# Performance work log

Measured on AMD Instinct MI355X. Metric: run time of the kernel, lower is better.

## Reference

```python
"""Two layers of a bidirectional hybrid encoder trunk (Griffin-style gated parallel token mixers).

Each layer computes:
  h = RMSNorm(x)
  one combined input projection h @ w_in, whose columns are partitioned into
    A: windowed GQA (8 q heads, 2 kv heads, |i-j| <= 128, learned per-head sink logit, QK-norm + RoPE)
    B: bidirectional order-2 Hyena (v, x1, x2 after centred width-3 depthwise convs; implicit two-sided
       long filters from an FFN over sinusoidal position features times an exponential decay window,
       applied by FFT convolution with zero padding to 2L)
    C: differential attention (4 heads, two softmax maps per head, learned lambda, QK-norm + RoPE,
       per-head RMS sub-norm, dense over all keys in 128-query blocks)
    G: three per-channel sigmoid gate logits (one D_MODEL-wide gate per branch)
  each branch projected to D_MODEL, merged as sum_i sigmoid(G_i) * branch_i, then one output projection
  x = x + merged @ w_out
  x = x + SwiGLU(RMSNorm(x))
Inputs: x (BATCH, SEQ, D_MODEL) float32 plus per-layer parameters stacked along a leading DEPTH axis.
Output: (BATCH, SEQ, D_MODEL).
"""
import math
import jax
import jax.numpy as jnp
from jax import lax

D_MODEL = 1024
BATCH = 8
SEQ = 2048
DEPTH = 2

HEAD_DIM = 64
ROPE_THETA = 10000.0
RMS_EPS = 1e-6
NEG_INF = -1e30
BLOCK = 128

A_Q_HEADS = 8
A_KV_HEADS = 2
A_GROUP = A_Q_HEADS // A_KV_HEADS
WINDOW = 128
A_Q_WIDTH = A_Q_HEADS * HEAD_DIM
A_KV_WIDTH = A_KV_HEADS * HEAD_DIM

HY_WIDTH = D_MODEL // 2
HY_ORDER = 2
HY_DIRS = 2
HY_SHORT = 3
HY_BANDS = 16
HY_POS_DIM = 1 + 2 * HY_BANDS
HY_FILTER_HIDDEN = 64
HY_DECAY_TARGET = 1e-2
HY_FAST_PCT = 0.3
HY_SLOW_PCT = 1.5

C_HEADS = 4
C_WIDTH = C_HEADS * 2 * HEAD_DIM

N_BRANCH = 3
IN_SIZES = (A_Q_WIDTH, A_KV_WIDTH, A_KV_WIDTH, (HY_ORDER + 1) * HY_WIDTH, C_WIDTH, C_WIDTH, C_WIDTH, N_BRANCH * D_MODEL)
IN_COLS = sum(IN_SIZES)
IN_SPLITS = tuple(sum(IN_SIZES[:i + 1]) for i in range(len(IN_SIZES) - 1))

D_FF = -(-8 * D_MODEL // (3 * 256)) * 256


def rms_norm(x, g):
    xf = x.astype(jnp.float32)
    y = xf * lax.rsqrt(jnp.mean(xf * xf, axis=-1, keepdims=True) + RMS_EPS)
    return (y * g.astype(jnp.float32)).astype(x.dtype)


def rope_tables(seq):
    pos = jnp.arange(seq, dtype=jnp.float32)
    inv = ROPE_THETA ** (-jnp.arange(0, HEAD_DIM, 2, dtype=jnp.float32) / HEAD_DIM)
    ang = pos[:, None] * inv[None, :]
    return jnp.cos(ang), jnp.sin(ang)


def apply_rope(x, cos, sin):
    c = cos[None, :, None, :].astype(x.dtype)
    s = sin[None, :, None, :].astype(x.dtype)
    x1, x2 = jnp.split(x, 2, axis=-1)
    return jnp.concatenate([x1 * c - x2 * s, x2 * c + x1 * s], axis=-1)


def window_attention(q, k, v, sink):
    B, S = q.shape[0], q.shape[1]
    nb = S // BLOCK
    span = BLOCK + 2 * WINDOW
    qb = q.reshape(B, nb, BLOCK, A_KV_HEADS, A_GROUP, HEAD_DIM)
    pad = ((0, 0), (WINDOW, WINDOW), (0, 0), (0, 0))
    kp = jnp.pad(k, pad)
    vp = jnp.pad(v, pad)
    idx = jnp.arange(nb)[:, None] * BLOCK + jnp.arange(span)[None, :]
    kb = kp[:, idx]
    vb = vp[:, idx]
    s = jnp.einsum('bnqhgd,bnkhd->bnhgqk', qb, kb).astype(jnp.float32) / math.sqrt(HEAD_DIM)
    q_pos = jnp.arange(nb)[:, None] * BLOCK + jnp.arange(BLOCK)[None, :]
    k_pos = idx - WINDOW
    dist = k_pos[:, None, :] - q_pos[:, :, None]
    valid = (jnp.abs(dist) <= WINDOW) & (k_pos[:, None, :] >= 0) & (k_pos[:, None, :] < S)
    s = jnp.where(valid[None, :, None, None], s, NEG_INF)
    sink_b = jnp.broadcast_to(sink.astype(jnp.float32).reshape(A_KV_HEADS, A_GROUP)[None, None, :, :, None, None], s.shape[:-1] + (1,))
    p = jax.nn.softmax(jnp.concatenate([s, sink_b], axis=-1), axis=-1)[..., :-1]
    o = jnp.einsum('bnhgqk,bnkhd->bnqhgd', p.astype(v.dtype), vb)
    return o.reshape(B, S, A_Q_HEADS * HEAD_DIM)


def diff_attention(q, k, v, lam):
    B, S = q.shape[0], q.shape[1]
    nb = S // BLOCK
    qb = q.reshape(B, nb, BLOCK, C_HEADS, 2, HEAD_DIM).transpose(1, 0, 3, 4, 2, 5)
    kt = k.transpose(0, 2, 3, 1, 4)
    vt = v.transpose(0, 2, 1, 3)

    def one_block(qblk):
        s = jnp.einsum('bhcqd,bhckd->bhcqk', qblk, kt).astype(jnp.float32) / math.sqrt(HEAD_DIM)
        p = jax.nn.softmax(s, axis=-1)
        a = p[:, :, 0] - lam * p[:, :, 1]
        return jnp.einsum('bhqk,bhkd->bhqd', a.astype(v.dtype), vt)

    o = lax.map(one_block, qb)
    return o.transpose(1, 0, 3, 2, 4).reshape(B, S, C_HEADS, 2 * HEAD_DIM)


def short_conv(u, w, b):
    L = u.shape[1]
    up = jnp.pad(u, ((0, 0), (1, 1), (0, 0)))
    return up[:, :L] * w[0] + up[:, 1:L + 1] * w[1] + up[:, 2:] * w[2] + b


def hyena_filters(L, w1, b1, f1, w2, b2, f2, w3):
    f32 = jnp.float32
    pos = jnp.arange(L, dtype=f32)
    t = pos / max(L - 1, 1)
    bands = jnp.arange(1, HY_BANDS + 1, dtype=f32)
    ang = 2.0 * math.pi * pos[:, None] * bands[None, :] / L
    z = jnp.concatenate([t[:, None], jnp.cos(ang), jnp.sin(ang)], axis=-1)
    h = jnp.sin(f1.astype(f32) * (z @ w1.astype(f32) + b1.astype(f32)))
    h = jnp.sin(f2.astype(f32) * (h @ w2.astype(f32) + b2.astype(f32)))
    h = (h @ w3.astype(f32)).reshape(L, HY_ORDER, HY_DIRS, HY_WIDTH)
    min_decay = math.log(HY_DECAY_TARGET) / HY_SLOW_PCT
    max_decay = math.log(HY_DECAY_TARGET) / HY_FAST_PCT
    deltas = jnp.abs(jnp.linspace(min_decay, max_decay, HY_WIDTH, dtype=f32))
    decay = jnp.exp(-t[:, None] * deltas[None, :])
    h = h * decay[:, None, None, :]
    fwd, bwd = h[:, :, 0], h[:, :, 1]
    c = jnp.concatenate([fwd[:1] + bwd[:1], fwd[1:], jnp.zeros_like(fwd[:1]), bwd[1:][::-1]], axis=0)
    return c * lax.rsqrt(jnp.sum(c * c, axis=0, keepdims=True) + RMS_EPS)


def fft_conv(u, cf):
    L = u.shape[1]
    U = jnp.fft.rfft(u.astype(jnp.float32), n=2 * L, axis=1)
    y = jnp.fft.irfft(U * cf[None], n=2 * L, axis=1)[:, :L]
    return y.astype(u.dtype)


def hyena_branch(u, conv_w, conv_b, w1, b1, f1, w2, b2, f2, w3, hy_d):
    L = u.shape[1]
    u = short_conv(u, conv_w, conv_b)
    v, x1, x2 = jnp.split(u, 3, axis=-1)
    cf = jnp.fft.rfft(hyena_filters(L, w1, b1, f1, w2, b2, f2, w3), axis=0)
    z = x1 * (fft_conv(v, cf[:, 0]) + hy_d[0] * v)
    z = x2 * (fft_conv(z, cf[:, 1]) + hy_d[1] * z)
    return z


def setup_inputs(seed: int = 0) -> dict:
    key = jax.random.key(seed)
    ks = jax.random.split(key, 40)

    def nrm(i, shape, scale):
        return jax.random.normal(ks[i], shape, dtype=jnp.float32) * scale

    def gain(i, shape):
        return 1.0 + nrm(i, shape, 0.05)

    L = DEPTH
    return {
        'x': nrm(0, (BATCH, SEQ, D_MODEL), 1.0),
        'norm1_g': gain(1, (L, D_MODEL)),
        'w_in': nrm(2, (L, D_MODEL, IN_COLS), D_MODEL ** -0.5),
        'sink_a': nrm(3, (L, A_Q_HEADS), 0.5),
        'qn_a': gain(4, (L, HEAD_DIM)),
        'kn_a': gain(5, (L, HEAD_DIM)),
        'conv_w': nrm(6, (L, HY_SHORT, (HY_ORDER + 1) * HY_WIDTH), 0.6),
        'conv_b': nrm(7, (L, (HY_ORDER + 1) * HY_WIDTH), 0.01),
        'filt_w1': nrm(8, (L, HY_POS_DIM, HY_FILTER_HIDDEN), HY_POS_DIM ** -0.5),
        'filt_b1': nrm(9, (L, HY_FILTER_HIDDEN), 0.1),
        'filt_f1': gain(10, (L, HY_FILTER_HIDDEN)),
        'filt_w2': nrm(11, (L, HY_FILTER_HIDDEN, HY_FILTER_HIDDEN), HY_FILTER_HIDDEN ** -0.5),
        'filt_b2': nrm(12, (L, HY_FILTER_HIDDEN), 0.1),
        'filt_f2': gain(13, (L, HY_FILTER_HIDDEN)),
        'filt_w3': nrm(14, (L, HY_FILTER_HIDDEN, HY_ORDER * HY_DIRS * HY_WIDTH), HY_FILTER_HIDDEN ** -0.5),
        'hy_d': nrm(15, (L, HY_ORDER, HY_WIDTH), 0.1),
        'qn_c': gain(16, (L, HEAD_DIM)),
        'kn_c': gain(17, (L, HEAD_DIM)),
        'lam_q1': nrm(18, (L, HEAD_DIM), 0.1),
        'lam_k1': nrm(19, (L, HEAD_DIM), 0.1),
        'lam_q2': nrm(20, (L, HEAD_DIM), 0.1),
        'lam_k2': nrm(21, (L, HEAD_DIM), 0.1),
        'subln_c': gain(22, (L, 2 * HEAD_DIM)),
        'w_oa': nrm(23, (L, A_Q_WIDTH, D_MODEL), A_Q_WIDTH ** -0.5),
        'w_ob': nrm(24, (L, HY_WIDTH, D_MODEL), HY_WIDTH ** -0.5),
        'w_oc': nrm(25, (L, C_WIDTH, D_MODEL), C_WIDTH ** -0.5),
        'w_out': nrm(26, (L, D_MODEL, D_MODEL), D_MODEL ** -0.5),
        'norm2_g': gain(27, (L, D_MODEL)),
        'ffn_w1': nrm(28, (L, D_MODEL, D_FF), D_MODEL ** -0.5),
        'ffn_w3': nrm(29, (L, D_MODEL, D_FF), D_MODEL ** -0.5),
        'ffn_w2': nrm(30, (L, D_FF, D_MODEL), D_FF ** -0.5),
    }


def reference(x, norm1_g, w_in, sink_a, qn_a, kn_a, conv_w, conv_b, filt_w1, filt_b1, filt_f1, filt_w2, filt_b2, filt_f2, filt_w3, hy_d, qn_c, kn_c, lam_q1, lam_k1, lam_q2, lam_k2, subln_c, w_oa, w_ob, w_oc, w_out, norm2_g, ffn_w1, ffn_w3, ffn_w2):
    B, S = x.shape[0], x.shape[1]
    cos, sin = rope_tables(S)
    for l in range(DEPTH):
        h = rms_norm(x, norm1_g[l])
        proj = h @ w_in[l]
        qa, ka, va, hy_in, qc, kc, vc, gate_logits = jnp.split(proj, IN_SPLITS, axis=-1)

        qa = apply_rope(rms_norm(qa.reshape(B, S, A_Q_HEADS, HEAD_DIM), qn_a[l]), cos, sin)
        ka = apply_rope(rms_norm(ka.reshape(B, S, A_KV_HEADS, HEAD_DIM), kn_a[l]), cos, sin)
        va = va.reshape(B, S, A_KV_HEADS, HEAD_DIM)
        out_a = window_attention(qa, ka, va, sink_a[l])

        out_b = hyena_branch(hy_in, conv_w[l], conv_b[l], filt_w1[l], filt_b1[l], filt_f1[l], filt_w2[l], filt_b2[l], filt_f2[l], filt_w3[l], hy_d[l])

        lambda_init = 0.8 - 0.6 * math.exp(-0.3 * l)
        lam = (jnp.exp(jnp.sum(lam_q1[l].astype(jnp.float32) * lam_k1[l].astype(jnp.float32)))
               - jnp.exp(jnp.sum(lam_q2[l].astype(jnp.float32) * lam_k2[l].astype(jnp.float32)))
               + lambda_init)
        qc = apply_rope(rms_norm(qc.reshape(B, S, 2 * C_HEADS, HEAD_DIM), qn_c[l]), cos, sin).reshape(B, S, C_HEADS, 2, HEAD_DIM)
        kc = apply_rope(rms_norm(kc.reshape(B, S, 2 * C_HEADS, HEAD_DIM), kn_c[l]), cos, sin).reshape(B, S, C_HEADS, 2, HEAD_DIM)
        vc = vc.reshape(B, S, C_HEADS, 2 * HEAD_DIM)
        out_c = diff_attention(qc, kc, vc, lam)
        out_c = (rms_norm(out_c, subln_c[l]) * (1.0 - lambda_init)).reshape(B, S, C_WIDTH)

        g = jax.nn.sigmoid(gate_logits.astype(jnp.float32)).reshape(B, S, N_BRANCH, D_MODEL).astype(x.dtype)
        merged = (g[:, :, 0] * (out_a @ w_oa[l])
                  + g[:, :, 1] * (out_b @ w_ob[l])
                  + g[:, :, 2] * (out_c @ w_oc[l]))
        x = x + merged @ w_out[l]

        h2 = rms_norm(x, norm2_g[l])
        x = x + (jax.nn.silu(h2 @ ffn_w1[l]) * (h2 @ ffn_w3[l])) @ ffn_w2[l]
    return x
```

## Files before the change

### kernel.hip

```cpp
#include <hip/hip_runtime.h>
#include <hip/hip_cooperative_groups.h>
#include <cstdint>
#include <cstdio>
namespace cg = cooperative_groups;

#define LAS __attribute__((address_space(3)))
typedef unsigned short bf16_t;
typedef short bf16x8 __attribute__((ext_vector_type(8)));
typedef short s16x4 __attribute__((ext_vector_type(4)));
typedef float f32x2 __attribute__((ext_vector_type(2)));
typedef float f32x4 __attribute__((ext_vector_type(4)));
typedef float f32x16 __attribute__((ext_vector_type(16)));
typedef unsigned u32x2 __attribute__((ext_vector_type(2)));
typedef unsigned u32x4 __attribute__((ext_vector_type(4)));
typedef __bf16 bf16x2_t __attribute__((ext_vector_type(2)));

constexpr int DM = 1024, NBATCH = 8, SEQ = 2048, MTOK = NBATCH * SEQ, DEPTH = 2;
constexpr int INC = 6912, NMAIN = 3840, DFF = 2816;
constexpr float RMS_EPS = 1e-6f;
constexpr float LOG2E = 1.4426950408889634f;
constexpr float QSCALE = 0.125f * LOG2E;
constexpr int NTHREADS = 512;
constexpr int LDS_BYTES = 147456;

constexpr size_t MiB = 1u << 20;
constexpr size_t WS_CTL = 0;
constexpr size_t CTL_ROWSSA = 0;
constexpr size_t CTL_ROWSSB = 128 * 1024;
constexpr size_t CTL_COS = 256 * 1024;
constexpr size_t CTL_SIN = 512 * 1024;
constexpr size_t CTL_LAM = 768 * 1024;
constexpr size_t CTL_TW = 768 * 1024 + 256;
constexpr size_t CTL_H2 = 1 * MiB;
constexpr size_t CTL_BAR = 2 * MiB;
constexpr size_t CTL_BAR_BYTES = 40960;
constexpr int LDS_BARST = LDS_BYTES - 64;
constexpr size_t WS_W = 4 * MiB;
constexpr size_t W_IN = WS_W;
constexpr size_t W_OA = W_IN + (size_t)INC * DM * 2;
constexpr size_t W_OUT = W_OA + 3 * (size_t)DM * 512 * 2;
constexpr size_t W_13 = W_OUT + (size_t)DM * DM * 2;
constexpr size_t W_2 = W_13 + (size_t)2 * DFF * DM * 2;
constexpr size_t WS_XB = 39 * MiB;
constexpr size_t WS_QA = 71 * MiB;
constexpr size_t WS_OB = 87 * MiB;
constexpr size_t WS_QC = 103 * MiB;
constexpr size_t WS_G = 119 * MiB;
constexpr size_t G_KA = WS_G, G_VA = WS_G + 4 * MiB, G_HY = WS_G + 8 * MiB, G_KC = WS_G + 56 * MiB, G_VC = WS_G + 72 * MiB;
constexpr size_t WS_S = 207 * MiB;
constexpr size_t WS_XB8 = 239 * MiB;
constexpr size_t CTL_FCTA = 3 * MiB + 512 * 1024;
constexpr size_t WS_ROWSSA = 2 * MiB + 512 * 1024;
constexpr size_t WS_ROWSSB = 3 * MiB;
constexpr size_t WS_END = 255 * MiB + 512 * 1024;
constexpr size_t CTL_CS = 3 * MiB + 768 * 1024;
constexpr size_t CS_IN = CTL_CS, CS_G = CTL_CS + 16384, CS_13 = CTL_CS + 32768;
constexpr int CTLW_XQCNT = 8192;
constexpr size_t WS_XSLOT = 255 * MiB;
constexpr int CTLW_W13MAX = 4096 + 256;
constexpr int CTLW_GWMAX = 4096;
static_assert(W_2 + (size_t)DM * DFF * 2 <= WS_XB, "weights fit");

struct Params {
    const float* in[31];
    float* out;
    unsigned char* ws;
    int lo, hi, coop, pad;
};
enum { I_X = 0, I_N1G, I_WIN, I_SINK, I_QNA, I_KNA, I_CONVW, I_CONVB, I_FW1, I_FB1, I_FF1, I_FW2, I_FB2, I_FF2, I_FW3, I_HYD, I_QNC, I_KNC, I_LQ1, I_LK1, I_LQ2, I_LK2, I_SUBLN,
       I_WOA, I_WOB, I_WOC, I_WOUT, I_N2G, I_FFW1, I_FFW3, I_FFW2 };

__device__ __forceinline__ unsigned pk2(float lo, float hi) { f32x2 v = {lo, hi}; bf16x2_t b = __builtin_convertvector(v, bf16x2_t); return __builtin_bit_cast(unsigned, b); }
__device__ __forceinline__ float bf2f(unsigned short b) { return __uint_as_float(((unsigned)b) << 16); }
__device__ __forceinline__ float bflo(unsigned w) { return __uint_as_float(w << 16); }
__device__ __forceinline__ float bfhi(unsigned w) { return __uint_as_float(w & 0xffff0000u); }
__device__ __forceinline__ unsigned short f2bf(float f) { return (unsigned short)(pk2(f, 0.f) & 0xffffu); }
__device__ __forceinline__ size_t opaque_zero() { unsigned z = 0; asm volatile("" : "+s"(z)); return (size_t)z; }
__device__ __forceinline__ float wave_sum(float v) {
#pragma unroll
    for (int o = 1; o < 64; o <<= 1) v += __shfl_xor(v, o);
    return v;
}
__device__ __forceinline__ void rows_rstd8(const float* rowss, int row0, float (&rs)[8]) {
    f32x4 q[8];
#pragma unroll
    for (int k = 0; k < 8; ++k) q[k] = *(const f32x4*)(rowss + (size_t)(row0 + (k >> 2) * 128 + (k & 3) * 16) * 4);
#pragma unroll
    for (int k = 0; k < 8; ++k) rs[k] = rsqrtf(((q[k][0] + q[k][1]) + (q[k][2] + q[k][3])) * (1.f / DM) + RMS_EPS);
}
__device__ __forceinline__ void rows_rstd8_lds(LAS const float* p, int fr, float (&rs)[8]) {
    f32x4 q[8];
#pragma unroll
    for (int k = 0; k < 8; ++k) q[k] = *(LAS const f32x4*)(p + (k >> 2) * 256 + ((k & 3) * 16 + fr) * 4);
#pragma unroll
    for (int k = 0; k < 8; ++k) rs[k] = rsqrtf(((q[k][0] + q[k][1]) + (q[k][2] + q[k][3])) * (1.f / DM) + RMS_EPS);
}
__device__ __forceinline__ int crow(int r, int hi) { return (r & 3) + 8 * (r >> 2) + 4 * hi; }

namespace pg8 {
constexpr int BM = 256, BK = 64, HALF = 128, HTB = HALF * BK * 2, STAGE_BYTES = 8 * HTB, NXCD = 8, WGM = 8;
constexpr int CS_OFF = STAGE_BYTES + 4096 + 8192;
constexpr int RS_OFF = STAGE_BYTES + 4096;
__host__ __device__ __forceinline__ int lds_byte(int r, int c) { const int st = (r >> 4) * 2 + (c >> 5), rr = r & 15, cc = c & 31, ob = rr * 64 + cc * 2; return st * 1024 + (ob ^ (((ob >> 9) & 1) << 5)); }
__host__ __device__ __forceinline__ void stage_rc(int b, int& R, int& C) { const int st = b / 1024, sb = b % 1024, swz = sb ^ (((sb >> 9) & 1) << 5); R = (st >> 1) * 16 + swz / 64; C = (st & 1) * 32 + (swz % 64) / 2; }
__host__ __device__ __forceinline__ int perm32(int rho) { const int n = rho >> 4, i = rho & 15; return 8 * (i >> 2) + 4 * n + (i & 3); }

struct Unit { int pm, pn, sub, half; };
struct Gemm { const bf16_t* A; const bf16_t* Bt; int M, N, K; size_t sA, sB; };

struct StaticOrder {
    int nM, nN, nwg, G, c;
    __host__ __device__ void init(int M, int N, int G_, int c_) { nM = M / BM; nN = N / BM; nwg = nM * nN; G = G_; c = c_; }
    __host__ __device__ void map(int L, Unit& u) const {
        int wgid = L; { const int q = nwg / NXCD, r = nwg % NXCD, xcd = wgid % NXCD, off = wgid / NXCD; wgid = (xcd < r ? xcd * (q + 1) : r * (q + 1) + (xcd - r) * q) + off; }
        const int nig = WGM * nN, gid = wgid / nig, fm = gid * WGM, gsz = (nM - fm) < WGM ? (nM - fm) : WGM;
        u.pm = fm + ((wgid % nig) % gsz); u.pn = (wgid % nig) / gsz; u.sub = 0; u.half = 0;
    }
    __host__ __device__ bool next(int i, Unit& u) const {
        const long L = (long)i * G + c; if (L >= nwg) return false;
        map((int)L, u); return true;
    }
};
struct TailSplitOrder {
    StaticOrder S; int full, rem;
    __device__ __forceinline__ void init(int M, int N, int G_, int c_) { S.init(M, N, G_, c_); full = (S.nwg / G_) * G_; rem = S.nwg - full; }
    __device__ __forceinline__ bool next(int i, Unit& u) const {
        const long L = (long)i * S.G + S.c;
        if (2 * rem != S.G || L < full) return S.next(i, u);
        if (i != full / S.G) return false;
        S.map(full + (S.c >> 1), u); u.half = 1 + (S.c & 1); return true;
    }
};
struct ChainOrder3 {
    StaticOrder S;
    __device__ __forceinline__ bool next(int i, Unit& u) const { const int q = i / 3; if (!S.next(q, u)) return false; u.sub = i - 3 * q; return true; }
};

typedef f32x4 Acc[2][2][4][2];
typedef int i32x4v __attribute__((ext_vector_type(4)));

template <class Epi, class Sched, bool ALIGN_EPI, bool SP2, bool ZERO, bool HALF_OK = false, bool I8 = false>
__device__ __forceinline__ void gemm_phase(LAS unsigned char* lds, const int tid, const Gemm g, const Sched& S, Epi& E, Acc& acc) {
    const int wid = __builtin_amdgcn_readfirstlane(tid >> 6), lane = tid & 63, wr = wid >> 2, wc = wid & 3, fr = lane & 15, fq = lane >> 4;
    constexpr int ES = I8 ? 1 : 2;
    const int K = g.K, nt = K * ES / (BK * 2);
    unsigned voffA[2], voffB[2];
#pragma unroll
    for (int i = 0; i < 2; ++i) { int R, C; stage_rc(tid * 16 + i * 8192, R, C); const int Rb = Epi::PERM ? ((R & ~31) + perm32(R & 31)) : R;
        voffA[i] = (unsigned)(R * K * ES + C * 2); voffB[i] = (unsigned)(Rb * K * ES + C * 2); }
    const size_t kstep = (size_t)(BK * 2);
    const size_t hstep = (size_t)HALF * K * ES;
    const size_t tstep = 2 * hstep;
    const unsigned ldsw = (unsigned)wid * 1024u;
    const int aoff = lds_byte(wr * 64 + fr, fq * 8), boff = lds_byte(wc * 32 + fr, fq * 8);
#define PG8_SA(b, h) (((b) * 2 + (h)) * HTB)
#define PG8_SB(b, h) ((4 + (b) * 2 + (h)) * HTB)
#define PG8_STAGE(bufoff, gbase, voff) do { _Pragma("unroll") for (int _i = 0; _i < 2; ++_i) \
        __builtin_amdgcn_global_load_lds((const unsigned*)((const char*)(gbase) + (voff)[_i]), (LAS unsigned*)(lds + (bufoff) + ldsw + _i * 8192), 16, 0, 0); } while (0)
#define PG8_LDA(dst, b, h) do { _Pragma("unroll") for (int m = 0; m < 4; ++m) _Pragma("unroll") for (int k = 0; k < 2; ++k) dst[m][k] = *(const LAS bf16x8*)(lds + PG8_SA(b, h) + aoff + m * 2048 + k * 1024); } while (0)
#define PG8_LDB(dst, b, h) do { _Pragma("unroll") for (int n = 0; n < 2; ++n) _Pragma("unroll") for (int k = 0; k < 2; ++k) dst[n][k] = *(const LAS bf16x8*)(lds + PG8_SB(b, h) + boff + n * 2048 + k * 1024); } while (0)
#define PG8_MMA(ai, bj, At, Bt) do { __builtin_amdgcn_s_setprio(1); _Pragma("unroll") for (int m = 0; m < 4; ++m) _Pragma("unroll") for (int n = 0; n < 2; ++n) { \
        _Pragma("unroll") for (int k = 0; k < 2; ++k) { \
        if constexpr (I8) acc[ai][bj][m][n] = __builtin_bit_cast(f32x4, __builtin_amdgcn_mfma_i32_16x16x64_i8(__builtin_bit_cast(i32x4v, Bt[n][k]), __builtin_bit_cast(i32x4v, At[m][k]), __builtin_bit_cast(i32x4v, acc[ai][bj][m][n]), 0, 0, 0)); \
        else acc[ai][bj][m][n] = __builtin_amdgcn_mfma_f32_16x16x32_bf16(Bt[n][k], At[m][k], acc[ai][bj][m][n], 0, 0, 0); } } \
        __builtin_amdgcn_s_setprio(0); } while (0)
#define PG8_WAIT_V(n) asm volatile("s_waitcnt vmcnt(" #n ")" ::: "memory")
#define PG8_WAIT_L(n) asm volatile("s_waitcnt lgkmcnt(" #n ")" ::: "memory")
#define PG8_BAR __builtin_amdgcn_s_barrier()
#define PG8_SCHED __builtin_amdgcn_sched_barrier(0)
#define PG8_ZERO_ACC() do { _Pragma("unroll") for (int a = 0; a < 2; ++a) _Pragma("unroll") for (int b = 0; b < 2; ++b) _Pragma("unroll") for (int m = 0; m < 4; ++m) _Pragma("unroll") for (int n = 0; n < 2; ++n) acc[a][b][m][n] = (f32x4){0.f, 0.f, 0.f, 0.f}; } while (0)
#define PG8_RS_LOAD(un, par) do { if constexpr (Epi::RS_LDS) { if (wc == 0) { _Pragma("unroll") for (int _a = 0; _a < 2; ++_a) \
        __builtin_amdgcn_global_load_lds((const unsigned*)(E.rowss + (size_t)((un).pm * 256 + _a * 128 + wr * 64 + lane) * 4), (LAS unsigned*)(lds + RS_OFF + (par) * 4096 + wr * 2048 + _a * 1024), 16, 0, 0); } } } while (0)
#define PG8_CS_LOAD(un, par) do { if constexpr (Epi::CS_LDS) { if (wid == 1) \
        __builtin_amdgcn_global_load_lds((const unsigned*)(E.cs_ptr(un) + 4 * lane), (LAS unsigned*)(lds + CS_OFF + (par) * 1024), 16, 0, 0); } } while (0)
    Unit cur, nxt; int ui = 0;
    if (!S.next(0, cur)) return;
    if (ZERO) PG8_ZERO_ACC();
    PG8_RS_LOAD(cur, 0); PG8_CS_LOAD(cur, 0);
    bf16x8 At[4][2], B0[2][2], B1[2][2];
    const char* cA = (const char*)g.A + (size_t)cur.sub * g.sA + (size_t)cur.pm * tstep; const char* cB = (const char*)g.Bt + (size_t)cur.sub * g.sB + (size_t)cur.pn * tstep;
    if constexpr (SP2) {
        PG8_STAGE(PG8_SB(0, 0), cB, voffB); PG8_STAGE(PG8_SB(0, 1), cB + hstep, voffB); PG8_STAGE(PG8_SA(0, 0), cA, voffA); PG8_STAGE(PG8_SA(0, 1), cA + hstep, voffA);
        if (wr == 1) PG8_BAR;
        PG8_WAIT_V(2); PG8_BAR;
        PG8_STAGE(PG8_SB(1, 0), cB + kstep, voffB); PG8_STAGE(PG8_SA(1, 0), cA + kstep, voffA); PG8_STAGE(PG8_SB(1, 1), cB + hstep + kstep, voffB);
        PG8_WAIT_V(6); PG8_BAR;
    } else {
        PG8_STAGE(PG8_SB(0, 0), cB, voffB); PG8_STAGE(PG8_SA(0, 0), cA, voffA); PG8_STAGE(PG8_SB(0, 1), cB + hstep, voffB); PG8_STAGE(PG8_SA(0, 1), cA + hstep, voffA);
        if (wr == 1) PG8_BAR;
        PG8_WAIT_V(4); PG8_BAR;
        PG8_STAGE(PG8_SB(1, 0), cB + kstep, voffB); PG8_STAGE(PG8_SA(1, 0), cA + kstep, voffA); PG8_STAGE(PG8_SB(1, 1), cB + hstep + kstep, voffB);
        PG8_WAIT_V(6); PG8_BAR;
    }
    for (;;) {
        const bool has_next = S.next(ui + 1, nxt);
        const char* nA = has_next ? (const char*)g.A + (size_t)nxt.sub * g.sA + (size_t)nxt.pm * tstep : cA; const char* nB = has_next ? (const char*)g.Bt + (size_t)nxt.sub * g.sB + (size_t)nxt.pn * tstep : cB;
        const bool do0 = !HALF_OK || cur.half != 2, do1 = !HALF_OK || cur.half != 1;
#pragma unroll 1
        for (int t = 0; t < nt; t += 2) {
            const bool last = (t == nt - 2);
            const char* a1 = cA + (size_t)(t + 1) * kstep;
            const char* a2 = last ? nA : cA + (size_t)(t + 2) * kstep; const char* b2 = last ? nB : cB + (size_t)(t + 2) * kstep;
            const char* a3 = a2 + kstep; const char* b3 = b2 + kstep;
            if constexpr (SP2) {
            PG8_LDB(B0, 0, 0); PG8_LDB(B1, 0, 1); PG8_SCHED; if (do0) PG8_LDA(At, 0, 0); PG8_STAGE(PG8_SA(1, 1), a1 + hstep, voffA);
            PG8_WAIT_V(8); PG8_WAIT_L(0); PG8_BAR; if (do0) { PG8_MMA(0, 0, At, B0); PG8_MMA(0, 1, At, B1); } PG8_BAR; PG8_SCHED;
            if (do1) PG8_LDA(At, 0, 1); PG8_STAGE(PG8_SB(0, 0), b2, voffB); PG8_STAGE(PG8_SB(0, 1), b2 + hstep, voffB); PG8_STAGE(PG8_SA(0, 0), a2, voffA);
            PG8_WAIT_V(8); PG8_WAIT_L(0); PG8_BAR; if (do1) { PG8_MMA(1, 0, At, B0); PG8_MMA(1, 1, At, B1); } PG8_BAR; PG8_SCHED;
            PG8_LDB(B0, 1, 0); PG8_LDB(B1, 1, 1); PG8_SCHED; if (do0) PG8_LDA(At, 1, 0); PG8_STAGE(PG8_SA(0, 1), a2 + hstep, voffA);
            PG8_WAIT_V(8); PG8_WAIT_L(0); PG8_BAR; if (do0) { PG8_MMA(0, 0, At, B0); PG8_MMA(0, 1, At, B1); } PG8_BAR; PG8_SCHED;
            if (do1) PG8_LDA(At, 1, 1); PG8_STAGE(PG8_SB(1, 0), b3, voffB); PG8_STAGE(PG8_SB(1, 1), b3 + hstep, voffB); PG8_STAGE(PG8_SA(1, 0), a3, voffA);
            PG8_WAIT_V(8); PG8_WAIT_L(0); PG8_BAR; if (do1) { PG8_MMA(1, 0, At, B0); PG8_MMA(1, 1, At, B1); } PG8_BAR; PG8_SCHED;
            } else {
            PG8_LDB(B0, 0, 0); PG8_SCHED; PG8_LDA(At, 0, 0); PG8_STAGE(PG8_SA(1, 1), a1 + hstep, voffA);
            PG8_WAIT_L(8); PG8_BAR; PG8_WAIT_L(0); PG8_MMA(0, 0, At, B0); PG8_BAR; PG8_SCHED;
            PG8_LDB(B1, 0, 1); PG8_STAGE(PG8_SB(0, 0), b2, voffB);
            PG8_BAR; PG8_WAIT_L(0); PG8_MMA(0, 1, At, B1); PG8_BAR;
            PG8_LDA(At, 0, 1); PG8_STAGE(PG8_SA(0, 0), a2, voffA);
            PG8_BAR; PG8_WAIT_L(0); PG8_MMA(1, 0, At, B0); PG8_BAR; PG8_SCHED;
            PG8_STAGE(PG8_SB(0, 1), b2 + hstep, voffB);
            PG8_WAIT_V(6); PG8_BAR; PG8_MMA(1, 1, At, B1); PG8_BAR;
            PG8_LDB(B0, 1, 0); PG8_SCHED; PG8_LDA(At, 1, 0); PG8_STAGE(PG8_SA(0, 1), a2 + hstep, voffA);
            PG8_WAIT_L(8); PG8_BAR; PG8_WAIT_L(0); PG8_MMA(0, 0, At, B0); PG8_BAR; PG8_SCHED;
            PG8_LDB(B1, 1, 1); PG8_STAGE(PG8_SB(1, 0), b3, voffB);
            PG8_BAR; PG8_WAIT_L(0); PG8_MMA(0, 1, At, B1); PG8_BAR;
            PG8_LDA(At, 1, 1); PG8_STAGE(PG8_SA(1, 0), a3, voffA);
            PG8_BAR; PG8_WAIT_L(0); PG8_MMA(1, 0, At, B0); PG8_BAR; PG8_SCHED;
            PG8_STAGE(PG8_SB(1, 1), b3 + hstep, voffB);
            PG8_WAIT_V(6); PG8_BAR; PG8_MMA(1, 1, At, B1); PG8_BAR;
            }
        }
        if constexpr (ALIGN_EPI) { if (wr == 0) PG8_BAR; }
        if constexpr (Epi::RS_LDS) E.rsl = (LAS const float*)(lds + RS_OFF + (ui & 1) * 4096 + wr * 2048);
        if constexpr (Epi::CS_LDS) E.csl = (LAS const float*)(lds + CS_OFF + (ui & 1) * 1024);
        const bool keep = E(acc, cur, wr, wc, fr, fq);
        if (!has_next) break;
        if (!keep) PG8_ZERO_ACC();
        cur = nxt; cA = nA; cB = nB; ++ui;
        PG8_RS_LOAD(cur, ui & 1); PG8_CS_LOAD(cur, ui & 1);
        if constexpr (ALIGN_EPI) { if (wr == 1) PG8_BAR; }
    }
    PG8_WAIT_V(0);
    if constexpr (!ALIGN_EPI) { if (wr == 0) PG8_BAR; }
    PG8_BAR;
#undef PG8_SA
#undef PG8_SB
#undef PG8_STAGE
#undef PG8_LDA
#undef PG8_LDB
#undef PG8_MMA
#undef PG8_WAIT_V
#undef PG8_WAIT_L
#undef PG8_BAR
#undef PG8_SCHED
#undef PG8_ZERO_ACC
#undef PG8_RS_LOAD
#undef PG8_CS_LOAD
}
}

#define XB_TMO      128
#define XB_XCNT(j)  (256  + 64 * (j))
#define XB_XSUB(j)  (1280 + 64 * (j))
#define XB_XGEN(j)  (2304 + 64 * (j))
#define XB_TOP      3328
#define XB_TOPGEN   3392
#define XCD_BAR_WORDS 3456
#define XB_SPIN_CAP (1u << 18)
__device__ __forceinline__ unsigned xb_ld(unsigned* p)              { return __hip_atomic_load(p, __ATOMIC_RELAXED, __HIP_MEMORY_SCOPE_AGENT); }
__device__ __forceinline__ unsigned xb_add(unsigned* p, unsigned v) { return __hip_atomic_fetch_add(p, v, __ATOMIC_RELAXED, __HIP_MEMORY_SCOPE_AGENT); }
__device__ __forceinline__ unsigned xb_xcc_id() { return (unsigned)__builtin_amdgcn_s_getreg((3 << 11) | 20) & 0xFu; }
#define XB_SPIN(cond, bar) do { unsigned _sp = 0; while (cond) { __builtin_amdgcn_s_sleep(1); \
    if ((++_sp & 255u) == 0u) { if (xb_ld(&(bar)[XB_TMO])) break; if (_sp > XB_SPIN_CAP) { atomicAdd(&(bar)[XB_TMO], 1u); break; } } } } while (0)
__device__ __forceinline__ unsigned q8(float t) { return __builtin_bit_cast(unsigned, __builtin_amdgcn_fmed3f(t, -127.f, 127.f) + 12582912.f); }
struct EpiInProj {
    static constexpr bool PERM = true, RS_LDS = true, CS_LDS = false;
    LAS const float* rsl;
    const float* rowss; const unsigned* csT; const unsigned* gp;
    bf16_t *QA, *KA, *VA, *QC, *KC, *VC, *HY;
    __device__ __forceinline__ bool operator()(pg8::Acc& acc, const pg8::Unit& u, int wr, int wc, int fr, int fq) const {
        const int g = 4 * u.pn + wc;
        int kind, ld, hd, gty = 0; bf16_t* dst;
        if (g < 8)       { kind = 2; dst = QA; ld = 512; hd = g; gty = 0; }
        else if (g < 10) { kind = 1; dst = KA; ld = 128; hd = g - 8; gty = 1; }
        else if (g < 12) { kind = 0; dst = VA; ld = 128; hd = g - 10; }
        else if (g < 20) { kind = 2; dst = QC; ld = 512; hd = g - 12; gty = 2; }
        else if (g < 28) { kind = 1; dst = KC; ld = 512; hd = g - 20; gty = 3; }
        else if (g < 36) { kind = 0; dst = VC; ld = 512; hd = g - 28; }
        else             { kind = 0; dst = HY; ld = 1536; hd = g - 36; }
        const int col0 = 64 * hd + 8 * fq;
        const float qs = (kind == 2) ? QSCALE : 1.f;
        float rs8[8]; rows_rstd8_lds(rsl, fr, rs8);
        const int rowb = u.pm * 256 + wr * 64 + fr;
        if (kind == 0) {
#pragma unroll
            for (int ai = 0; ai < 2; ++ai)
#pragma unroll
                for (int m = 0; m < 4; ++m) {
                    const int row = rowb + ai * 128 + m * 16;
                    const float rstd = rs8[ai * 4 + m];
                    const f32x4 a0 = acc[ai][0][m][0] * rstd, a1 = acc[ai][0][m][1] * rstd, b0 = acc[ai][1][m][0] * rstd, b1 = acc[ai][1][m][1] * rstd;
                    u32x4 wa, wb;
                    wa.x = pk2(a0[0], a0[1]); wa.y = pk2(a0[2], a0[3]); wa.z = pk2(a1[0], a1[1]); wa.w = pk2(a1[2], a1[3]);
                    wb.x = pk2(b0[0], b0[1]); wb.y = pk2(b0[2], b0[3]); wb.z = pk2(b1[0], b1[1]); wb.w = pk2(b1[2], b1[3]);
                    if (g >= 36) {
                        bf16_t* rp = dst + ((size_t)(8 * hd + fq) * MTOK + row) * 8;
                        *(u32x4*)rp = wa; *(u32x4*)(rp + (size_t)4 * MTOK * 8) = wb;
                    } else {
                        bf16_t* rp = dst + (size_t)row * ld + col0;
                        *(u32x4*)rp = wa; *(u32x4*)(rp + 32) = wb;
                    }
                }
        } else {
            const u32x4 gq0 = *(const u32x4*)(gp + gty * 32 + 8 * fq), gq1 = *(const u32x4*)(gp + gty * 32 + 8 * fq + 4);
            u32x4 cs[2][2];
            { const unsigned* cp = csT + (rowb & (SEQ - 1)) * 32 + 8 * fq; cs[0][0] = *(const u32x4*)cp; cs[0][1] = *(const u32x4*)(cp + 4); }
#pragma unroll
            for (int it = 0; it < 8; ++it) {
                const int ai = it >> 2, m = it & 3;
                const int row = rowb + ai * 128 + m * 16;
                if (it + 1 < 8) { const int nrow = rowb + ((it + 1) >> 2) * 128 + ((it + 1) & 3) * 16; const unsigned* cp = csT + (nrow & (SEQ - 1)) * 32 + 8 * fq;
                    cs[(it + 1) & 1][0] = *(const u32x4*)cp; cs[(it + 1) & 1][1] = *(const u32x4*)(cp + 4); }
                const float rstd = rs8[it];
                float ss = 0.f;
#pragma unroll
                for (int n = 0; n < 2; ++n)
#pragma unroll
                    for (int i = 0; i < 4; ++i) { const float x = acc[ai][0][m][n][i], y = acc[ai][1][m][n][i]; ss += x * x + y * y; }
                ss += __shfl_xor(ss, 16); ss += __shfl_xor(ss, 32);
                const float f = rstd * rsqrtf(ss * rstd * rstd * (1.f / 64.f) + RMS_EPS) * qs;
                u32x4 wa, wb;
#pragma unroll
                for (int n = 0; n < 2; ++n) {
                    const u32x4 gq = n ? gq1 : gq0, cq = cs[it & 1][n];
                    float ra[4], rb[4];
#pragma unroll
                    for (int i = 0; i < 4; ++i) {
                        const float ga = (float)__builtin_bit_cast(_Float16, (unsigned short)(gq[i] & 0xffffu)), gb = (float)__builtin_bit_cast(_Float16, (unsigned short)(gq[i] >> 16));
                        const float c = (float)__builtin_bit_cast(_Float16, (unsigned short)(cq[i] & 0xffffu)), sn = (float)__builtin_bit_cast(_Float16, (unsigned short)(cq[i] >> 16));
                        const float x = acc[ai][0][m][n][i] * (f * ga), y = acc[ai][1][m][n][i] * (f * gb);
                        ra[i] = x * c - y * sn; rb[i] = y * c + x * sn;
                    }
                    if (n == 0) { wa.x = pk2(ra[0], ra[1]); wa.y = pk2(ra[2], ra[3]); wb.x = pk2(rb[0], rb[1]); wb.y = pk2(rb[2], rb[3]); }
                    else        { wa.z = pk2(ra[0], ra[1]); wa.w = pk2(ra[2], ra[3]); wb.z = pk2(rb[0], rb[1]); wb.w = pk2(rb[2], rb[3]); }
                }
                bf16_t* rp = dst + (size_t)row * ld + col0;
                *(u32x4*)rp = wa; *(u32x4*)(rp + 32) = wb;
                asm volatile("" ::: "memory");
            }
        }
        return false;
    }
};

#ifndef MERGE_PD
#define MERGE_PD 2
#endif
__device__ __forceinline__ unsigned gate_q(float a) {
    const float t = __builtin_amdgcn_fmed3f(__builtin_fmaf(__builtin_amdgcn_exp2f(a), 1.f / 255.f, 1.f / 255.f), 0.f, 1.f);
    return __builtin_bit_cast(unsigned, __builtin_amdgcn_rcpf(t) + 8388608.f);
}
__device__ __forceinline__ unsigned pack_b0(unsigned u0, unsigned u1, unsigned u2, unsigned u3) {
    return __builtin_amdgcn_perm(__builtin_amdgcn_perm(u3, u2, 0x0c0c0400u), __builtin_amdgcn_perm(u1, u0, 0x0c0c0400u), 0x05040100u);
}
struct EpiGate {
    static constexpr bool PERM = true, RS_LDS = true, CS_LDS = true;
    LAS const float* rsl; LAS const float* csl;
    int tid; const float* rowss; const float* cs; u32x4* scr0;
    __device__ __forceinline__ const float* cs_ptr(const pg8::Unit& u) const { return cs + u.sub * DM + u.pn * 256; }
    __device__ __forceinline__ bool operator()(pg8::Acc& acc, const pg8::Unit& u, int wr, int wc, int fr, int fq) const {
        u32x4* scr = scr0 + ((size_t)(u.pm * 4 + u.pn) * 3 + u.sub) * 8 * 512 + tid;
        float rs8[8];
#pragma unroll
        for (int k = 0; k < 8; ++k) rs8[k] = rsl[(k >> 2) * 256 + ((k & 3) * 16 + fr) * 4];
        f32x4 cq[2][2];
#pragma unroll
        for (int bj = 0; bj < 2; ++bj)
#pragma unroll
            for (int n = 0; n < 2; ++n) cq[bj][n] = *(const LAS f32x4*)(csl + bj * 128 + wc * 32 + 8 * fq + 4 * n) * (-LOG2E);
#pragma unroll
        for (int ai = 0; ai < 2; ++ai)
#pragma unroll
            for (int m = 0; m < 4; ++m) {
                const float rs = rs8[ai * 4 + m];
                unsigned pw[4];
#pragma unroll
                for (int bj = 0; bj < 2; ++bj) {
                    const pg8::i32x4v i0 = __builtin_bit_cast(pg8::i32x4v, acc[ai][bj][m][0]), i1 = __builtin_bit_cast(pg8::i32x4v, acc[ai][bj][m][1]);
                    const f32x4 v0 = (f32x4){(float)i0[0], (float)i0[1], (float)i0[2], (float)i0[3]} * cq[bj][0], v1 = (f32x4){(float)i1[0], (float)i1[1], (float)i1[2], (float)i1[3]} * cq[bj][1];
                    pw[bj * 2] = pack_b0(gate_q(v0[0] * rs), gate_q(v0[1] * rs), gate_q(v0[2] * rs), gate_q(v0[3] * rs));
                    pw[bj * 2 + 1] = pack_b0(gate_q(v1[0] * rs), gate_q(v1[1] * rs), gate_q(v1[2] * rs), gate_q(v1[3] * rs));
                }
                u32x4 w; w.x = pw[0]; w.y = pw[1]; w.z = pw[2]; w.w = pw[3];
                scr[(size_t)(ai * 4 + m) * 512] = w;
            }
        return false;
    }
};
__device__ __forceinline__ float ub(unsigned w, int k) { return (float)((w >> (8 * k)) & 0xffu); }
struct EpiMerge {
    static constexpr bool PERM = true, RS_LDS = false, CS_LDS = false;
    static constexpr int PD = MERGE_PD;
    int tid; const u32x4* scr0; bf16_t* merged;
    __device__ __forceinline__ bool operator()(pg8::Acc& acc, const pg8::Unit& u, int wr, int wc, int fr, int fq) const {
        const int sub = u.sub;
        const u32x4* sa_p = scr0 + ((size_t)(u.pm * 4 + u.pn) * 3 + sub) * 8 * 512 + tid;
        u32x4 wa[8], wb[8];
#pragma unroll
        for (int it = 0; it < PD; ++it) { wa[it] = sa_p[(size_t)it * 512]; if (sub < 2) wb[it] = sa_p[(size_t)(8 + it) * 512]; }
#pragma unroll
        for (int it = 0; it < 8; ++it) {
            const int ai = it >> 2, m = it & 3;
            const int row = u.pm * 256 + ai * 128 + wr * 64 + m * 16 + fr;
            if (it + PD < 8) { wa[it + PD] = sa_p[(size_t)(it + PD) * 512]; if (sub < 2) wb[it + PD] = sa_p[(size_t)(8 + it + PD) * 512]; }
#pragma unroll
            for (int bj = 0; bj < 2; ++bj) {
                f32x4& v0 = acc[ai][bj][m][0]; f32x4& v1 = acc[ai][bj][m][1];
                const unsigned a0 = bj ? wa[it].z : wa[it].x, a1 = bj ? wa[it].w : wa[it].y;
                if (sub < 2) {
                    const unsigned b0 = bj ? wb[it].z : wb[it].x, b1 = bj ? wb[it].w : wb[it].y;
#pragma unroll
                    for (int i = 0; i < 4; ++i) { v0[i] *= ub(a0, i) * __builtin_amdgcn_rcpf(ub(b0, i)); v1[i] *= ub(a1, i) * __builtin_amdgcn_rcpf(ub(b1, i)); }
                } else {
                    constexpr float C = 1.f / 255.f;
                    u32x4 w; w.x = pk2(v0[0] * (ub(a0, 0) * C), v0[1] * (ub(a0, 1) * C)); w.y = pk2(v0[2] * (ub(a0, 2) * C), v0[3] * (ub(a0, 3) * C));
                    w.z = pk2(v1[0] * (ub(a1, 0) * C), v1[1] * (ub(a1, 1) * C)); w.w = pk2(v1[2] * (ub(a1, 2) * C), v1[3] * (ub(a1, 3) * C));
                    *(u32x4*)(merged + (size_t)row * DM + u.pn * 256 + bj * 128 + wc * 32 + 8 * fq) = w;
                }
            }
            asm volatile("" ::: "memory");
        }
        return sub < 2;
    }
};

template <bool FINAL> struct EpiResid {
    static constexpr bool PERM = true, RS_LDS = false, CS_LDS = false;
    bf16_t* xb; float* xout; float* rowss; bool dry; LAS float* red; int tid;
    unsigned char* xq; float* fct; unsigned long long* xslot; unsigned* xcnt; unsigned* bar; unsigned want;
    __device__ __forceinline__ bool operator()(pg8::Acc& acc, const pg8::Unit& u, int wr, int wc, int fr, int fq) const {
        if (dry) return false;
        const bool qz = !FINAL && xq != nullptr;
#pragma unroll
        for (int ai = 0; ai < 2; ++ai)
#pragma unroll
            for (int m = 0; m < 4; ++m) {
                const int row = u.pm * 256 + ai * 128 + wr * 64 + m * 16 + fr;
                float ss = 0.f, am = 0.f;
#pragma unroll
                for (int bj = 0; bj < 2; ++bj) {
                    const size_t off = (size_t)row * DM + u.pn * 256 + bj * 128 + wc * 32 + 8 * fq;
                    const u32x4 xo = *(const u32x4*)(xb + off);
                    const f32x4 a0 = acc[ai][bj][m][0], a1 = acc[ai][bj][m][1];
                    float xn[8] = {bflo(xo.x) + a0[0], bfhi(xo.x) + a0[1], bflo(xo.y) + a0[2], bfhi(xo.y) + a0[3], bflo(xo.z) + a1[0], bfhi(xo.z) + a1[1], bflo(xo.w) + a1[2], bfhi(xo.w) + a1[3]};
                    if (FINAL) {
                        *(f32x4*)(xout + off) = (f32x4){xn[0], xn[1], xn[2], xn[3]}; *(f32x4*)(xout + off + 4) = (f32x4){xn[4], xn[5], xn[6], xn[7]};
                    } else {
                        u32x4 w; w.x = pk2(xn[0], xn[1]); w.y = pk2(xn[2], xn[3]); w.z = pk2(xn[4], xn[5]); w.w = pk2(xn[6], xn[7]);
                        *(u32x4*)(xb + off) = w;
                        const float r[8] = {bflo(w.x), bfhi(w.x), bflo(w.y), bfhi(w.y), bflo(w.z), bfhi(w.z), bflo(w.w), bfhi(w.w)};
#pragma unroll
                        for (int i = 0; i < 8; ++i) { ss += r[i] * r[i]; am = fmaxf(am, fabsf(r[i])); }
                        acc[ai][bj][m][0] = (f32x4){r[0], r[1], r[2], r[3]}; acc[ai][bj][m][1] = (f32x4){r[4], r[5], r[6], r[7]};
                    }
                }
                if (!FINAL) { ss += __shfl_xor(ss, 16); ss += __shfl_xor(ss, 32); am = fmaxf(am, __shfl_xor(am, 16)); am = fmaxf(am, __shfl_xor(am, 32));
                    if (fq == 0) { const int rl = ai * 128 + wr * 64 + m * 16 + fr; red[rl * 4 + wc] = ss; red[1024 + rl * 4 + wc] = am; } }
            }
        if (!FINAL) {
            asm volatile("s_waitcnt lgkmcnt(0)" ::: "memory"); __builtin_amdgcn_s_barrier(); asm volatile("" ::: "memory");
            if (tid < 256) { const f32x4 p = *(const LAS f32x4*)(red + tid * 4); const float st = (p[0] + p[1]) + (p[2] + p[3]);
                rowss[(size_t)(u.pm * 256 + tid) * 4 + u.pn] = st;
                if (qz) { const f32x4 a = *(const LAS f32x4*)(red + 1024 + tid * 4); const float at = fmaxf(fmaxf(a[0], a[1]), fmaxf(a[2], a[3]));
                    __hip_atomic_store(xslot + (size_t)(u.pm * 256 + tid) * 4 + u.pn, ((unsigned long long)__builtin_bit_cast(unsigned, at) << 32) | __builtin_bit_cast(unsigned, st), __ATOMIC_RELAXED, __HIP_MEMORY_SCOPE_AGENT); } }
            if (qz) {
                asm volatile("s_waitcnt vmcnt(0)" ::: "memory");
                if (tid < 256 && (tid & 63) == 0) (void)xb_add(xcnt + 16 * u.pm, 1u);
                if (tid == 0) XB_SPIN(xb_ld(xcnt + 16 * u.pm) < want, bar);
                asm volatile("s_waitcnt vmcnt(0) lgkmcnt(0)" ::: "memory"); __builtin_amdgcn_s_barrier(); asm volatile("" ::: "memory");
                if (tid < 256) {
                    const unsigned long long* sl = xslot + (size_t)(u.pm * 256 + tid) * 4; float st[4], at[4];
#pragma unroll
                    for (int t = 0; t < 4; ++t) { const unsigned long long w = __hip_atomic_load(sl + t, __ATOMIC_RELAXED, __HIP_MEMORY_SCOPE_AGENT); st[t] = __builtin_bit_cast(float, (unsigned)w); at[t] = __builtin_bit_cast(float, (unsigned)(w >> 32)); }
                    const float amax = fmaxf(fmaxf(at[0], at[1]), fmaxf(at[2], at[3]));
                    red[2048 + tid] = amax > 0.f ? 127.f / amax : 0.f;
                    if (u.pn == 0) *(f32x4*)(fct + (size_t)(u.pm * 256 + tid) * 4) = (f32x4){rsqrtf(((st[0] + st[1]) + (st[2] + st[3])) * (1.f / DM) + RMS_EPS) * amax * (1.f / 127.f), 0.f, 0.f, 0.f};
                }
                asm volatile("s_waitcnt lgkmcnt(0)" ::: "memory"); __builtin_amdgcn_s_barrier(); asm volatile("" ::: "memory");
#pragma unroll
                for (int ai = 0; ai < 2; ++ai)
#pragma unroll
                    for (int m = 0; m < 4; ++m) {
                        const int rl = ai * 128 + wr * 64 + m * 16 + fr; const float sc = red[2048 + rl];
#pragma unroll
                        for (int bj = 0; bj < 2; ++bj) {
                            const f32x4 v0 = acc[ai][bj][m][0] * sc, v1 = acc[ai][bj][m][1] * sc;
                            *(u32x2*)(xq + (size_t)(u.pm * 256 + rl) * DM + u.pn * 256 + bj * 128 + wc * 32 + 8 * fq) = (u32x2){pack_b0(q8(v0[0]), q8(v0[1]), q8(v0[2]), q8(v0[3])), pack_b0(q8(v1[0]), q8(v1[1]), q8(v1[2]), q8(v1[3]))};
                        }
                    }
            }
            asm volatile("s_waitcnt lgkmcnt(0)" ::: "memory"); __builtin_amdgcn_s_barrier(); asm volatile("" ::: "memory");
        }
        return false;
    }
};

struct EpiSwiGLU {
    static constexpr bool PERM = true, RS_LDS = true, CS_LDS = true;
    LAS const float* rsl; LAS const float* csl;
    const float* rowss; const float* cs; bf16_t* act; bool dry;
    __device__ __forceinline__ const float* cs_ptr(const pg8::Unit& u) const { return cs + u.pn * 256; }
    __device__ __forceinline__ bool operator()(pg8::Acc& acc, const pg8::Unit& u, int wr, int wc, int fr, int fq) const {
        if (dry) return false;
        float rs8[8];
#pragma unroll
        for (int k = 0; k < 8; ++k) rs8[k] = rsl[(k >> 2) * 256 + ((k & 3) * 16 + fr) * 4];
        f32x4 cq[2][2];
#pragma unroll
        for (int bj = 0; bj < 2; ++bj)
#pragma unroll
            for (int n = 0; n < 2; ++n) cq[bj][n] = *(const LAS f32x4*)(csl + bj * 128 + wc * 32 + 8 * fq + 4 * n);
#pragma unroll
        for (int ai = 0; ai < 2; ++ai) {
            if (u.half == 2 - ai) continue;
#pragma unroll
            for (int m = 0; m < 4; ++m) {
                const int row = u.pm * 256 + ai * 128 + wr * 64 + m * 16 + fr;
                const float rstd = rs8[ai * 4 + m];
                float o[8];
#pragma unroll
                for (int n = 0; n < 2; ++n) {
                    const pg8::i32x4v ia = __builtin_bit_cast(pg8::i32x4v, acc[ai][0][m][n]), ib = __builtin_bit_cast(pg8::i32x4v, acc[ai][1][m][n]);
#pragma unroll
                    for (int i = 0; i < 4; ++i) {
                        const float a = (float)ia[i] * (rstd * cq[0][n][i]), b = (float)ib[i] * (rstd * cq[1][n][i]);
                        o[4 * n + i] = a * __builtin_amdgcn_rcpf(1.f + __builtin_amdgcn_exp2f(-a * LOG2E)) * b;
                    }
                }
                u32x4 w; w.x = pk2(o[0], o[1]); w.y = pk2(o[2], o[3]); w.z = pk2(o[4], o[5]); w.w = pk2(o[6], o[7]);
                *(u32x4*)(act + (size_t)row * DFF + u.pn * 128 + wc * 32 + 8 * fq) = w;
            }
        }
        return false;
    }
};

struct XcdBarrier { unsigned* bar; unsigned x; volatile LAS unsigned* st; };
__device__ __forceinline__ XcdBarrier xcd_barrier_post(unsigned* bar, volatile LAS unsigned* st) {
    XcdBarrier b; b.bar = bar; b.x = xb_xcc_id(); b.st = st;
    if (threadIdx.x == 0) (void)xb_add(&bar[XB_XCNT(b.x)], 1u);
    return b;
}
__device__ __forceinline__ void xcd_barrier_complete(unsigned* bar, unsigned x, unsigned& nloc, unsigned& nx) {
    const unsigned G = gridDim.x * gridDim.y * gridDim.z;
    unsigned sum, cnt, mine, sp = 0u;
    for (;;) {
        sum = 0u; cnt = 0u; mine = 0u;
#pragma unroll
        for (unsigned j = 0; j < 16; ++j) { const unsigned c = xb_ld(&bar[XB_XCNT(j)]); sum += c; cnt += (c > 0u) ? 1u : 0u; mine = (j == x) ? c : mine; }
        if (sum == G) break;
        __builtin_amdgcn_s_sleep(1);
        if ((++sp & 255u) == 0u) { if (xb_ld(&bar[XB_TMO])) break; if (sp > XB_SPIN_CAP) { atomicAdd(&bar[XB_TMO], 1u); break; } }
    }
    nloc = mine > 0u ? mine : 1u; nx = cnt > 0u ? cnt : 1u;
}
__device__ __forceinline__ void xcd_barrier(const XcdBarrier& b) {
    asm volatile("s_waitcnt vmcnt(0)" ::: "memory");
    __syncthreads();
    if (threadIdx.x == 0) {
        unsigned* bar = b.bar;
        __builtin_amdgcn_s_waitcnt(0);
        unsigned nloc = b.st[0], nx = b.st[1];
        if (nloc == 0u) { xcd_barrier_complete(bar, b.x, nloc, nx); b.st[0] = nloc; b.st[1] = nx; }
        const unsigned old = xb_add(&bar[XB_XSUB(b.x)], 1u);
        const unsigned gen = old / nloc;
        if (old + 1u == (gen + 1u) * nloc) {
            __builtin_amdgcn_fence(__ATOMIC_RELEASE, "agent");
            asm volatile("s_waitcnt vmcnt(0)" ::: "memory");
            const unsigned og = xb_add(&bar[XB_TOP], 1u);
            const unsigned tg = og / nx;
            if (og + 1u == (tg + 1u) * nx) xb_add(&bar[XB_TOPGEN], 1u);
            else XB_SPIN(xb_ld(&bar[XB_TOPGEN]) == tg, bar);
            __builtin_amdgcn_fence(__ATOMIC_ACQUIRE, "agent");
            xb_add(&bar[XB_XGEN(b.x)], 1u);
            asm volatile("s_waitcnt vmcnt(0)" ::: "memory");
        } else {
            XB_SPIN(xb_ld(&bar[XB_XGEN(b.x)]) == gen, bar);
            __builtin_amdgcn_fence(__ATOMIC_ACQUIRE, "agent");
            asm volatile("s_waitcnt vmcnt(0)" ::: "memory");
        }
    }
    __syncthreads();
}

#define FUSE_XQ(F) ((F).G == (MTOK / 256) * (DM / 256))
struct Frame {
    LAS unsigned char* lds;
    int tid, lane, wave, G, bid;
    bool dry;
    const Params* P;
};

template <bool WANTMAX = false>
__device__ __forceinline__ float transpose_item(const float* W, int N, int k0, int n0, bf16_t* WT, int K, int drow_lo, int drow_hi, const float* gain, LAS float* scr, int lane) {
    float mx = 0.f;
#pragma unroll
    for (int h = 0; h < 2; ++h) {
        f32x4 v[8];
#pragma unroll
        for (int i = 0; i < 8; ++i) { const int kk = 4 * (8 * h + i) + (lane >> 4); v[i] = __builtin_nontemporal_load((const f32x4*)(W + (size_t)(k0 + kk) * N + n0 + 4 * (lane & 15))); }
#pragma unroll
        for (int i = 0; i < 8; ++i) { const int kk = 4 * (8 * h + i) + (lane >> 4); f32x4 w = v[i]; if (gain) w = w * gain[k0 + kk];
            if (WANTMAX) mx = fmaxf(mx, fmaxf(fmaxf(fabsf(w[0]), fabsf(w[1])), fmaxf(fabsf(w[2]), fabsf(w[3]))));
            LAS float* d = scr + kk * 65 + 4 * (lane & 15); d[0] = w[0]; d[1] = w[1]; d[2] = w[2]; d[3] = w[3]; }
    }
    asm volatile("s_waitcnt lgkmcnt(0)" ::: "memory");
    const int c = lane & 7;
#pragma unroll
    for (int j = 0; j < 8; ++j) { const int n = (lane >> 3) + 8 * j; const LAS float* s = scr + (8 * c) * 65 + n;
        u32x4 o; o.x = pk2(s[0 * 65], s[1 * 65]); o.y = pk2(s[2 * 65], s[3 * 65]); o.z = pk2(s[4 * 65], s[5 * 65]); o.w = pk2(s[6 * 65], s[7 * 65]);
        const int drow = (n < 32) ? drow_lo + n : drow_hi + n - 32;
        *(u32x4*)(WT + (size_t)drow * K + k0 + 8 * c) = o; }
    asm volatile("s_waitcnt lgkmcnt(0)" ::: "memory");
    return mx;
}
__device__ __forceinline__ float absmax_item(const float* W, int N, int k0, int n0, const float* gain, int lane) {
    float mx = 0.f;
#pragma unroll
    for (int h = 0; h < 2; ++h) {
        f32x4 v[8];
#pragma unroll
        for (int i = 0; i < 8; ++i) { const int kk = 4 * (8 * h + i) + (lane >> 4); v[i] = *(const f32x4*)(W + (size_t)(k0 + kk) * N + n0 + 4 * (lane & 15)); }
#pragma unroll
        for (int i = 0; i < 8; ++i) { const int kk = 4 * (8 * h + i) + (lane >> 4); const float g = fabsf(gain[k0 + kk]);
            mx = fmaxf(mx, g * fmaxf(fmaxf(fabsf(v[i][0]), fabsf(v[i][1])), fmaxf(fabsf(v[i][2]), fabsf(v[i][3])))); }
    }
#pragma unroll
    for (int o = 32; o > 0; o >>= 1) mx = fmaxf(mx, __shfl_xor(mx, o));
    return mx;
}
__device__ __forceinline__ void transpose_item_i8(const float* W, int N, int k0, int n0, unsigned char* WT8, int K, int drow0, const float* gain, float scale, LAS float* scr, int lane) {
#pragma unroll
    for (int h = 0; h < 2; ++h) {
        f32x4 v[8];
#pragma unroll
        for (int i = 0; i < 8; ++i) { const int kk = 4 * (8 * h + i) + (lane >> 4); v[i] = __builtin_nontemporal_load((const f32x4*)(W + (size_t)(k0 + kk) * N + n0 + 4 * (lane & 15))); }
#pragma unroll
        for (int i = 0; i < 8; ++i) { const int kk = 4 * (8 * h + i) + (lane >> 4); const f32x4 w = v[i] * (gain[k0 + kk] * scale);
            LAS float* d = scr + kk * 65 + 4 * (lane & 15); d[0] = w[0]; d[1] = w[1]; d[2] = w[2]; d[3] = w[3]; }
    }
    asm volatile("s_waitcnt lgkmcnt(0)" ::: "memory");
    const int c = lane & 7;
#pragma unroll
    for (int j = 0; j < 8; ++j) { const int n = (lane >> 3) + 8 * j; const LAS float* s = scr + (8 * c) * 65 + n;
        const unsigned lo = pack_b0(q8(s[0 * 65]), q8(s[1 * 65]), q8(s[2 * 65]), q8(s[3 * 65])), hi = pack_b0(q8(s[4 * 65]), q8(s[5 * 65]), q8(s[6 * 65]), q8(s[7 * 65]));
        *(u32x2*)(WT8 + (size_t)(drow0 + n) * K + k0 + 8 * c) = (u32x2){lo, hi}; }
    asm volatile("s_waitcnt lgkmcnt(0)" ::: "memory");
}
__device__ __forceinline__ void colgroup_i8(const Frame& F, const float* W, int N, int n0, unsigned char* WT8, int drow_lo, int drow_hi, const float* gain, float* cscale) {
    LAS float* scr = (LAS float*)(F.lds + F.wave * 16640);
    LAS float* cmx = (LAS float*)(F.lds + 8 * 16640);
    const int lane = F.lane, wave = F.wave;
    float cm[4] = {0.f, 0.f, 0.f, 0.f};
#pragma unroll 1
    for (int b = 0; b < 2; ++b) { const int k0 = 64 * (2 * wave + b);
#pragma unroll
        for (int h = 0; h < 2; ++h) {
            f32x4 v[8];
#pragma unroll
            for (int i = 0; i < 8; ++i) { const int kk = 4 * (8 * h + i) + (lane >> 4); v[i] = *(const f32x4*)(W + (size_t)(k0 + kk) * N + n0 + 4 * (lane & 15)); }
#pragma unroll
            for (int i = 0; i < 8; ++i) { const int kk = 4 * (8 * h + i) + (lane >> 4); const float g = fabsf(gain[k0 + kk]);
#pragma unroll
                for (int j = 0; j < 4; ++j) cm[j] = fmaxf(cm[j], g * fabsf(v[i][j])); }
        }
    }
#pragma unroll
    for (int j = 0; j < 4; ++j) { cm[j] = fmaxf(cm[j], __shfl_xor(cm[j], 16)); cm[j] = fmaxf(cm[j], __shfl_xor(cm[j], 32)); }
    if (lane < 16) *(LAS f32x4*)(cmx + wave * 64 + 4 * lane) = (f32x4){cm[0], cm[1], cm[2], cm[3]};
    asm volatile("s_waitcnt lgkmcnt(0)" ::: "memory"); __syncthreads();
    f32x4 mxv = *(const LAS f32x4*)(cmx + 4 * (lane & 15));
#pragma unroll
    for (int w = 1; w < 8; ++w) { const f32x4 t = *(const LAS f32x4*)(cmx + w * 64 + 4 * (lane & 15)); mxv = (f32x4){fmaxf(mxv[0], t[0]), fmaxf(mxv[1], t[1]), fmaxf(mxv[2], t[2]), fmaxf(mxv[3], t[3])}; }
    float sc[4];
#pragma unroll
    for (int j = 0; j < 4; ++j) sc[j] = mxv[j] > 0.f ? 127.f / mxv[j] : 0.f;
    if (wave == 0 && lane < 16) {
#pragma unroll
        for (int j = 0; j < 4; ++j) { const int n = 4 * lane + j; cscale[n < 32 ? drow_lo + n : drow_hi + n - 32] = mxv[j] * (1.f / 127.f); } }
#pragma unroll 1
    for (int b = 0; b < 2; ++b) { const int k0 = 64 * (2 * wave + b);
#pragma unroll
        for (int h = 0; h < 2; ++h) {
            f32x4 v[8];
#pragma unroll
            for (int i = 0; i < 8; ++i) { const int kk = 4 * (8 * h + i) + (lane >> 4); v[i] = __builtin_nontemporal_load((const f32x4*)(W + (size_t)(k0 + kk) * N + n0 + 4 * (lane & 15))); }
#pragma unroll
            for (int i = 0; i < 8; ++i) { const int kk = 4 * (8 * h + i) + (lane >> 4); const float g = gain[k0 + kk];
                LAS float* d = scr + kk * 65 + 4 * (lane & 15); d[0] = v[i][0] * (g * sc[0]); d[1] = v[i][1] * (g * sc[1]); d[2] = v[i][2] * (g * sc[2]); d[3] = v[i][3] * (g * sc[3]); }
        }
        asm volatile("s_waitcnt lgkmcnt(0)" ::: "memory");
        const int c = lane & 7;
#pragma unroll
        for (int j = 0; j < 8; ++j) { const int n = (lane >> 3) + 8 * j; const LAS float* s = scr + (8 * c) * 65 + n;
            const unsigned lo = pack_b0(q8(s[0 * 65]), q8(s[1 * 65]), q8(s[2 * 65]), q8(s[3 * 65])), hi = pack_b0(q8(s[4 * 65]), q8(s[5 * 65]), q8(s[6 * 65]), q8(s[7 * 65]));
            *(u32x2*)(WT8 + (size_t)(n < 32 ? drow_lo + n : drow_hi + n - 32) * DM + k0 + 8 * c) = (u32x2){lo, hi}; }
        asm volatile("s_waitcnt lgkmcnt(0)" ::: "memory");
    }
    __syncthreads();
}
__device__ __forceinline__ int inproj_base(int g) {
    if (g < 8) return 64 * g;
    if (g < 10) return 512 + 64 * (g - 8);
    if (g < 12) return 640 + 64 * (g - 10);
    if (g < 20) return 2304 + 64 * (g - 12);
    if (g < 28) return 2816 + 64 * (g - 20);
    if (g < 36) return 3328 + 64 * (g - 28);
    return 768 + 64 * (g - 36);
}
__device__ __forceinline__ void p0_weights(const Frame& F, int l) {
    const Params& P = *F.P;
    LAS float* scr = (LAS float*)(F.lds + F.wave * 16640);
    const int gw = F.bid * 8 + F.wave, NGW = F.G * 8;
    unsigned char* ws = P.ws + opaque_zero();
    const float* w_in = P.in[I_WIN] + (size_t)l * DM * INC;
    const float* n1g = P.in[I_N1G] + l * DM; const float* n2g = P.in[I_N2G] + l * DM;
    constexpr int NCG = 48 + 88;
    for (int it = F.G - 1 - F.bid; it < NCG; it += F.G) {
        if (it < 48) colgroup_i8(F, w_in, INC, NMAIN + 64 * it, ws + W_IN + (size_t)NMAIN * DM * 2, 64 * it, 64 * it + 32, n1g, (float*)(ws + CS_G));
        else { const int r = it - 48, which = r / 44, c = 64 * (r % 44), d0 = 256 * (c >> 7) + 128 * which + (c & 127);
            colgroup_i8(F, P.in[which ? I_FFW3 : I_FFW1] + (size_t)l * DM * DFF, DFF, c, ws + W_13, d0, d0 + 32, n2g, (float*)(ws + CS_13)); }
    }
    constexpr int N1 = 60 * 16, N2 = 0, N3 = 3 * 128, N4 = 256, N5 = 0, N6 = 44 * 16;
    constexpr int NIT = N1 + N2 + N3 + N4 + N5 + N6;
    const int nfree = F.G - NCG, pw0 = nfree > 0 ? gw : gw, pstride = nfree > 0 ? nfree * 8 : NGW;
    if (nfree > 0 && F.bid >= nfree) return;
    for (int it = pw0; it < NIT; it += pstride) {
        int r = it;
        if (r < N1) { const int g = r / 16, kb = r % 16; const int d0 = 256 * (g >> 2) + 32 * (g & 3);
            transpose_item(w_in, INC, 64 * kb, inproj_base(g), (bf16_t*)(ws + W_IN), DM, d0, d0 + 128, n1g, scr, F.lane); continue; }
        r -= N1;
        r -= N2;
        if (r < N3) { const int w = r / 128, q = r % 128, cb = q / 8, kb = q % 8;
            const float* src = P.in[I_WOA + w] + (size_t)l * 512 * DM;
            transpose_item(src, DM, 64 * kb, 64 * cb, (bf16_t*)(ws + W_OA) + (size_t)w * DM * 512, 512, 64 * cb, 64 * cb + 32, nullptr, scr, F.lane); continue; }
        r -= N3;
        if (r < N4) { const int cb = r / 16, kb = r % 16;
            transpose_item(P.in[I_WOUT] + (size_t)l * DM * DM, DM, 64 * kb, 64 * cb, (bf16_t*)(ws + W_OUT), DM, 64 * cb, 64 * cb + 32, nullptr, scr, F.lane); continue; }
        r -= N4;
        r -= N5;
        { const int cb = r / 44, kb = r % 44;
            transpose_item(P.in[I_FFW2] + (size_t)l * DFF * DM, DM, 64 * kb, 64 * cb, (bf16_t*)(ws + W_2), DFF, 64 * cb, 64 * cb + 32, nullptr, scr, F.lane); }
    }
}
__device__ __forceinline__ void p0_misc(const Frame& F) {
    const Params& P = *F.P;
    unsigned char* ws = P.ws + opaque_zero();
    const int gw = F.bid * 8 + F.wave, NGW = F.G * 8, lane = F.lane;
    const int gt = F.bid * NTHREADS + F.tid, NGT = F.G * NTHREADS;
    float* rowssA = (float*)(ws + WS_ROWSSA);
    const float* x = P.in[I_X]; bf16_t* xb = (bf16_t*)(ws + WS_XB);
    for (int m = gw; m < MTOK; m += NGW) {
        const f32x4* xr = (const f32x4*)(x + (size_t)m * DM) + lane;
        float s = 0.f; f32x4 v[4];
#pragma unroll
        for (int j = 0; j < 4; ++j) { v[j] = __builtin_nontemporal_load(xr + 64 * j); s += v[j][0] * v[j][0] + v[j][1] * v[j][1] + v[j][2] * v[j][2] + v[j][3] * v[j][3]; }
        s = wave_sum(s);
        u32x2* o = (u32x2*)(xb + (size_t)m * DM) + lane;
        float mx = 0.f; u32x2 wv[4];
#pragma unroll
        for (int j = 0; j < 4; ++j) { u32x2 w; w.x = pk2(v[j][0], v[j][1]); w.y = pk2(v[j][2], v[j][3]); o[64 * j] = w; wv[j] = w;
            mx = fmaxf(mx, fmaxf(fmaxf(fabsf(bflo(w.x)), fabsf(bfhi(w.x))), fmaxf(fabsf(bflo(w.y)), fabsf(bfhi(w.y))))); }
        if (lane < 4) rowssA[(size_t)m * 4 + lane] = (lane == 0) ? s : 0.f;
#pragma unroll
        for (int o2 = 32; o2 > 0; o2 >>= 1) mx = fmaxf(mx, __shfl_xor(mx, o2));
        { const float sc = mx > 0.f ? 127.f / mx : 0.f; unsigned* q = (unsigned*)(ws + WS_XB8 + (size_t)m * DM) + lane;
#pragma unroll
          for (int j = 0; j < 4; ++j) q[64 * j] = pack_b0(q8(bflo(wv[j].x) * sc), q8(bfhi(wv[j].x) * sc), q8(bflo(wv[j].y) * sc), q8(bfhi(wv[j].y) * sc));
          if (lane == 0) *(f32x4*)((float*)(ws + CTL_FCTA) + (size_t)m * 4) = (f32x4){rsqrtf(s * (1.f / DM) + RMS_EPS) * mx * (1.f / 127.f), 0.f, 0.f, 0.f}; }
    }
    unsigned* csT = (unsigned*)(ws + CTL_COS);
    for (int i = gt; i < SEQ * 32; i += NGT) { const int pos = i >> 5, k = i & 31;
        const double inv = exp(-(double)k / 32.0 * log(10000.0)); const double ang = (double)pos * inv;
        const _Float16 ch = (_Float16)(float)cos(ang), sh = (_Float16)(float)sin(ang);
        csT[i] = (unsigned)__builtin_bit_cast(unsigned short, ch) | ((unsigned)__builtin_bit_cast(unsigned short, sh) << 16); }
    f32x2* tw = (f32x2*)(ws + CTL_TW);
    for (int i = gt; i < 2048; i += NGT) { float s, c; sincospif(-(float)i * (1.f / 2048.f), &s, &c); tw[i] = (f32x2){c, s}; }
    { unsigned* gp = (unsigned*)(ws + CTL_SIN);
      for (int i = gt; i < DEPTH * 4 * 32; i += NGT) { const int l = i >> 7, ty = (i >> 5) & 3, d = i & 31;
          const float* gsrc = P.in[ty == 0 ? I_QNA : (ty == 1 ? I_KNA : (ty == 2 ? I_QNC : I_KNC))] + l * 64;
          const _Float16 lo = (_Float16)gsrc[d], hi = (_Float16)gsrc[d + 32];
          gp[i] = (unsigned)__builtin_bit_cast(unsigned short, lo) | ((unsigned)__builtin_bit_cast(unsigned short, hi) << 16); } }
    if (gt < DEPTH) { const int l = gt; float a = 0.f, b = 0.f;
        for (int i = 0; i < 64; ++i) { a += P.in[I_LQ1][l * 64 + i] * P.in[I_LK1][l * 64 + i]; b += P.in[I_LQ2][l * 64 + i] * P.in[I_LK2][l * 64 + i]; }
        const float li = 0.8f - 0.6f * expf(-0.3f * (float)l);
        ((float*)(ws + CTL_LAM))[l] = expf(a) - expf(b) + li; }
    float* H2 = (float*)(ws + CTL_H2);
    for (int it = gw; it < DEPTH * SEQ; it += NGW) {
        const int l = it / SEQ, t = it % SEQ;
        const float* w1 = P.in[I_FW1] + l * 33 * 64; const float* w2 = P.in[I_FW2] + l * 64 * 64;
        const int band = (lane & 15) + 1; const int ph = (t * band) & 2047;
        float sv, cv; sincospif((float)ph * (1.f / 1024.f), &sv, &cv);
        float pre = P.in[I_FB1][l * 64 + lane] + ((float)t / (float)(SEQ - 1)) * w1[lane];
#pragma unroll
        for (int k = 0; k < 16; ++k) { pre += __shfl(cv, k) * w1[(1 + k) * 64 + lane]; pre += __shfl(sv, k) * w1[(17 + k) * 64 + lane]; }
        const float h1 = sinf(P.in[I_FF1][l * 64 + lane] * pre);
        float pre2 = P.in[I_FB2][l * 64 + lane];
        for (int j = 0; j < 64; ++j) pre2 += __shfl(h1, j) * w2[j * 64 + lane];
        ((bf16_t*)H2)[(size_t)it * 64 + lane] = f2bf(sinf(P.in[I_FF2][l * 64 + lane] * pre2));
    }
}

__device__ __forceinline__ f32x2 cmul(f32x2 a, f32x2 b) { return (f32x2){a.x * b.x - a.y * b.y, a.x * b.y + a.y * b.x}; }
__device__ __forceinline__ f32x2 cmulc(f32x2 a, f32x2 b) { return (f32x2){a.x * b.x + a.y * b.y, a.y * b.x - a.x * b.y}; }
__device__ __forceinline__ f32x2 mul_mi(f32x2 a) { return (f32x2){a.y, -a.x}; }
__device__ __forceinline__ f32x2 mul_pi(f32x2 a) { return (f32x2){-a.y, a.x}; }
constexpr float RS2 = 0.70710678118654752f;
__device__ __forceinline__ int pidx(int i) { return i + (i >> 3); }
struct Tw3 { f32x2 w1, w2, w3; };
struct TwF { f32x2 w1, s1, w2, s2, w3, s3; };
struct TwI { f32x2 c1, t1, c2, t2, c3, t3; };
__device__ __forceinline__ f32x2 cm2(f32x2 a, f32x2 w, f32x2 s) { const f32x2 t = (f32x2){a.x, a.x} * w; return __builtin_elementwise_fma((f32x2){a.y, a.y}, s, t); }
__device__ __forceinline__ TwF tw_fwd(const Tw3& t) { return TwF{t.w1, (f32x2){-t.w1.y, t.w1.x}, t.w2, (f32x2){-t.w2.y, t.w2.x}, t.w3, (f32x2){-t.w3.y, t.w3.x}}; }
__device__ __forceinline__ TwI tw_inv(const Tw3& t) { return TwI{(f32x2){t.w1.x, -t.w1.y}, (f32x2){t.w1.y, t.w1.x}, (f32x2){t.w2.x, -t.w2.y}, (f32x2){t.w2.y, t.w2.x}, (f32x2){t.w3.x, -t.w3.y}, (f32x2){t.w3.y, t.w3.x}}; }
template <bool UNIT> __device__ __forceinline__ void r8_fwd(f32x2 (&v)[8], const TwF& T) {
    {
        f32x2 d0 = v[0] - v[4], d1 = v[1] - v[5], d2 = v[2] - v[6], d3 = v[3] - v[7];
        v[0] = v[0] + v[4]; v[1] = v[1] + v[5]; v[2] = v[2] + v[6]; v[3] = v[3] + v[7];
        d1 = (f32x2){(d1.x + d1.y) * RS2, (d1.y - d1.x) * RS2};
        d2 = mul_mi(d2);
        d3 = (f32x2){(d3.y - d3.x) * RS2, -(d3.x + d3.y) * RS2};
        if (UNIT) { v[4] = d0; v[5] = d1; v[6] = d2; v[7] = d3; }
        else { v[4] = cm2(d0, T.w1, T.s1); v[5] = cm2(d1, T.w1, T.s1); v[6] = cm2(d2, T.w1, T.s1); v[7] = cm2(d3, T.w1, T.s1); }
    }
#pragma unroll
    for (int q = 0; q < 8; q += 4) {
        const f32x2 d0 = v[q] - v[q + 2], d1 = mul_mi(v[q + 1] - v[q + 3]);
        v[q] = v[q] + v[q + 2]; v[q + 1] = v[q + 1] + v[q + 3];
        if (UNIT) { v[q + 2] = d0; v[q + 3] = d1; } else { v[q + 2] = cm2(d0, T.w2, T.s2); v[q + 3] = cm2(d1, T.w2, T.s2); }
    }
#pragma unroll
    for (int q = 0; q < 8; q += 2) { const f32x2 d = v[q] - v[q + 1]; v[q] = v[q] + v[q + 1]; v[q + 1] = UNIT ? d : cm2(d, T.w3, T.s3); }
}
template <bool UNIT> __device__ __forceinline__ void r8_inv(f32x2 (&v)[8], const TwI& T) {
#pragma unroll
    for (int q = 0; q < 8; q += 2) { const f32x2 b = UNIT ? v[q + 1] : cm2(v[q + 1], T.c3, T.t3), a = v[q]; v[q] = a + b; v[q + 1] = a - b; }
#pragma unroll
    for (int q = 0; q < 8; q += 4) {
        const f32x2 b0 = UNIT ? v[q + 2] : cm2(v[q + 2], T.c2, T.t2), b1 = mul_pi(UNIT ? v[q + 3] : cm2(v[q + 3], T.c2, T.t2)), a0 = v[q], a1 = v[q + 1];
        v[q] = a0 + b0; v[q + 2] = a0 - b0; v[q + 1] = a1 + b1; v[q + 3] = a1 - b1;
    }
    {
        const f32x2 b0 = UNIT ? v[4] : cm2(v[4], T.c1, T.t1); f32x2 b1 = UNIT ? v[5] : cm2(v[5], T.c1, T.t1); const f32x2 b2 = mul_pi(UNIT ? v[6] : cm2(v[6], T.c1, T.t1)); f32x2 b3 = UNIT ? v[7] : cm2(v[7], T.c1, T.t1);
        b1 = (f32x2){(b1.x - b1.y) * RS2, (b1.x + b1.y) * RS2};
        b3 = (f32x2){-(b3.x + b3.y) * RS2, (b3.x - b3.y) * RS2};
        const f32x2 a0 = v[0], a1 = v[1], a2 = v[2], a3 = v[3];
        v[0] = a0 + b0; v[4] = a0 - b0; v[1] = a1 + b1; v[5] = a1 - b1; v[2] = a2 + b2; v[6] = a2 - b2; v[3] = a3 + b3; v[7] = a3 - b3;
    }
}
__device__ __forceinline__ void wave_lds_sync() { asm volatile("s_waitcnt lgkmcnt(0)" ::: "memory"); }
struct FftTw { Tw3 w512, w64, w8; };
__device__ __forceinline__ Tw3 tw3_make(int e) {
    Tw3 t; float s, c;
    sincospif(-(float)e * (1.f / 2048.f), &s, &c); t.w1 = (f32x2){c, s};
    sincospif(-(float)(2 * e) * (1.f / 2048.f), &s, &c); t.w2 = (f32x2){c, s};
    sincospif(-(float)(4 * e) * (1.f / 2048.f), &s, &c); t.w3 = (f32x2){c, s};
    return t;
}
__device__ __forceinline__ FftTw fft_twiddles(int tid) { FftTw t; t.w512 = tw3_make(tid); t.w64 = tw3_make(8 * (tid & 63)); t.w8 = tw3_make(64 * (tid & 7)); return t; }
template <int SP> __device__ __forceinline__ int fft_base(int tid) { return (tid / SP) * 8 * SP + (tid & (SP - 1)); }
template <int SP> __device__ __forceinline__ void fft_ld(const LAS f32x2* X, int tid, f32x2 (&v)[8]) {
    const int base = fft_base<SP>(tid);
#pragma unroll
    for (int j = 0; j < 8; ++j) v[j] = X[pidx(base + j * SP)];
}
template <int SP> __device__ __forceinline__ void fft_st(LAS f32x2* X, int tid, const f32x2 (&v)[8]) {
    const int base = fft_base<SP>(tid);
#pragma unroll
    for (int j = 0; j < 8; ++j) X[pidx(base + j * SP)] = v[j];
}
template <int SP> __device__ __forceinline__ void fft_pass_fwd(LAS f32x2* X, int tid, const Tw3& w) { const TwF T = tw_fwd(w); f32x2 v[8]; fft_ld<SP>(X, tid, v); r8_fwd<false>(v, T); fft_st<SP>(X, tid, v); }
template <int SP> __device__ __forceinline__ void fft_pass_inv(LAS f32x2* X, int tid, const Tw3& w) { const TwI T = tw_inv(w); f32x2 v[8]; fft_ld<SP>(X, tid, v); r8_inv<false>(v, T); fft_st<SP>(X, tid, v); }

constexpr int HY_STG = 0, HY_STG_BYTES = 2 * 2050 * 16, HY_X = 65664, HY_X_BYTES = 4608 * 8, HY_RED = HY_X + HY_X_BYTES;
static_assert(HY_STG_BYTES <= HY_X && HY_X + 2 * HY_X_BYTES <= LDS_BARST, "hyena lds");

constexpr int HM_RS = 192, HM_PLANE = 32 * HM_RS, HM_STG = 0, HM_STG_BYTES = 16 * HM_PLANE;
constexpr int HM_FT = HM_STG_BYTES, HM_FRS = 136, HM_FTBL = 64 * HM_FRS;
constexpr int HM_WT = HM_FT + 3 * HM_FTBL, HM_END = HM_WT + 4096 * 4;
static_assert(HM_END + 128 <= LDS_BARST, "hyena mfma lds");
__device__ __forceinline__ bf16x8 hm_ld_tr(const LAS unsigned char* p) {
    const s16x4 lo4 = __builtin_amdgcn_ds_read_tr16_b64_v4i16((LAS s16x4*)p);
    const s16x4 hi4 = __builtin_amdgcn_ds_read_tr16_b64_v4i16((LAS s16x4*)(p + 4 * HM_RS));
    return (bf16x8){lo4[0], lo4[1], lo4[2], lo4[3], hi4[0], hi4[1], hi4[2], hi4[3]};
}
__device__ __forceinline__ bf16x8 hm_ld2(const LAS unsigned char* p, int off2) {
    const u32x2 a = *(const LAS u32x2*)p, b = *(const LAS u32x2*)(p + off2);
    return __builtin_bit_cast(bf16x8, (u32x4){a.x, a.y, b.x, b.y});
}
__device__ __forceinline__ bf16x8 hm_pack(const f32x16& t, int s) {
    u32x4 w; w.x = pk2(t[8 * s + 0], t[8 * s + 1]); w.y = pk2(t[8 * s + 2], t[8 * s + 3]); w.z = pk2(t[8 * s + 4], t[8 * s + 5]); w.w = pk2(t[8 * s + 6], t[8 * s + 7]);
    return __builtin_bit_cast(bf16x8, w);
}
#define HM_MFMA(a, b, c) __builtin_amdgcn_mfma_f32_32x32x16_bf16(a, b, c, 0, 0, 0)
struct HmF3 { bf16x8 r, i, n; };
__device__ __forceinline__ HmF3 hm_ldf(const LAS unsigned char* fp, int off2) { HmF3 f; f.r = hm_ld2(fp, off2); f.i = hm_ld2(fp + HM_FTBL, off2); f.n = hm_ld2(fp + 2 * HM_FTBL, off2); return f; }
__device__ __forceinline__ void hm_conv_wave(LAS unsigned char* lds, int lane, int ch, const f32x2* H) {
    const int r32 = lane & 31, h = lane >> 5;
    LAS unsigned char* PR = lds + HM_STG + (ch * 2) * HM_PLANE; LAS unsigned char* PI = PR + HM_PLANE;
    const LAS unsigned char* FT = lds + HM_FT; const LAS unsigned* WT = (const LAS unsigned*)(lds + HM_WT);
    f32x16 xr[2], xi[2];
#pragma unroll
    for (int nt = 0; nt < 2; ++nt)
#pragma unroll
        for (int r = 0; r < 16; ++r) { xr[nt][r] = 0.f; xi[nt][r] = 0.f; }
    const int trow0 = 8 * h + ((lane & 15) >> 2), tcol0 = 16 * ((lane >> 4) & 1) + 4 * (lane & 3);
#pragma unroll 1
    for (int c1 = 0; c1 < 2; ++c1) {
        const int k1 = 32 * c1 + r32;
        bf16x8 yrB[4], yiB[4];
        {
            const LAS unsigned char* fb = FT + k1 * HM_FRS + 8 * h * 2;
            bf16x8 aR = hm_ld_tr(PR + trow0 * HM_RS + tcol0 * 2), aI = hm_ld_tr(PI + trow0 * HM_RS + tcol0 * 2);
            HmF3 f = hm_ldf(fb, 8);
#pragma unroll
            for (int rt = 0; rt < 2; ++rt) {
                f32x16 yr, yi;
#pragma unroll
                for (int r = 0; r < 16; ++r) { yr[r] = 0.f; yi[r] = 0.f; }
#pragma unroll
                for (int ks = 0; ks < 2; ++ks) {
                    const int g = 2 * rt + ks;
                    bf16x8 aRn = aR, aIn = aI; HmF3 fn = f;
                    if (g + 1 < 4) { const int rt2 = (g + 1) >> 1, ks2 = (g + 1) & 1;
                        aRn = hm_ld_tr(PR + (16 * ks2 + trow0) * HM_RS + (32 * rt2 + tcol0) * 2); aIn = hm_ld_tr(PI + (16 * ks2 + trow0) * HM_RS + (32 * rt2 + tcol0) * 2);
                        fn = hm_ldf(fb + 16 * ks2 * 2, 8); }
                    yr = HM_MFMA(aR, f.r, yr); yr = HM_MFMA(aI, f.n, yr);
                    yi = HM_MFMA(aR, f.i, yi); yi = HM_MFMA(aI, f.r, yi);
                    asm volatile("" ::: "memory");
                    aR = aRn; aI = aIn; f = fn;
                }
#pragma unroll
                for (int r = 0; r < 16; ++r) {
                    const int n2 = 32 * rt + (r & 3) + 8 * (r >> 2) + 4 * h;
                    const unsigned w = WT[k1 * n2];
                    const float wr = (float)__builtin_bit_cast(_Float16, (unsigned short)(w & 0xffffu)), wi = (float)__builtin_bit_cast(_Float16, (unsigned short)(w >> 16));
                    const float a = yr[r], b = yi[r];
                    yr[r] = a * wr - b * wi; yi[r] = a * wi + b * wr;
                }
#pragma unroll
                for (int s = 0; s < 2; ++s) { yrB[2 * rt + s] = hm_pack(yr, s); yiB[2 * rt + s] = hm_pack(yi, s); }
            }
        }
        bf16x8 zrA[4], ziA[4];
#pragma unroll
        for (int kt = 0; kt < 2; ++kt) {
            f32x16 zr, zi;
#pragma unroll
            for (int r = 0; r < 16; ++r) { zr[r] = 0.f; zi[r] = 0.f; }
            f32x2 hv[16];
#pragma unroll
            for (int r = 0; r < 16; ++r) hv[r] = H[(32 * kt + (r & 3) + 8 * (r >> 2) + 4 * h) * 64 + k1];
            const LAS unsigned char* fb = FT + (32 * kt + r32) * HM_FRS + 4 * h * 2;
            HmF3 f = hm_ldf(fb, 16);
#pragma unroll
            for (int q = 0; q < 4; ++q) {
                HmF3 fn = f; if (q + 1 < 4) fn = hm_ldf(fb + 16 * (q + 1) * 2, 16);
                zr = HM_MFMA(f.r, yrB[q], zr); zr = HM_MFMA(f.n, yiB[q], zr);
                zi = HM_MFMA(f.i, yrB[q], zi); zi = HM_MFMA(f.r, yiB[q], zi);
                asm volatile("" ::: "memory");
                f = fn;
            }
#pragma unroll
            for (int r = 0; r < 16; ++r) {
                const float a = zr[r], b = zi[r];
                zr[r] = a * hv[r].x - b * hv[r].y; zi[r] = a * hv[r].y + b * hv[r].x;
            }
#pragma unroll
            for (int s = 0; s < 2; ++s) { zrA[2 * kt + s] = hm_pack(zr, s); ziA[2 * kt + s] = hm_pack(zi, s); }
        }
#pragma unroll
        for (int nt = 0; nt < 2; ++nt) {
            const int n2 = 32 * nt + r32;
            f32x16 vr, vi;
#pragma unroll
            for (int r = 0; r < 16; ++r) { vr[r] = 0.f; vi[r] = 0.f; }
            const LAS unsigned char* fb = FT + n2 * HM_FRS + 4 * h * 2;
            HmF3 f = hm_ldf(fb, 16);
#pragma unroll
            for (int q = 0; q < 4; ++q) {
                HmF3 fn = f; if (q + 1 < 4) fn = hm_ldf(fb + 16 * (q + 1) * 2, 16);
                vr = HM_MFMA(zrA[q], f.r, vr); vr = HM_MFMA(ziA[q], f.i, vr);
                vi = HM_MFMA(ziA[q], f.r, vi); vi = HM_MFMA(zrA[q], f.n, vi);
                asm volatile("" ::: "memory");
                f = fn;
            }
            const LAS unsigned char* f4 = FT + r32 * HM_FRS + (32 * c1 + 4 * h) * 2;
            HmF3 g0 = hm_ldf(f4, 16), g1 = hm_ldf(f4 + 16 * 2, 16);
#pragma unroll
            for (int r = 0; r < 16; ++r) {
                const int kk = 32 * c1 + (r & 3) + 8 * (r >> 2) + 4 * h;
                const unsigned w = WT[kk * n2];
                const float wr = (float)__builtin_bit_cast(_Float16, (unsigned short)(w & 0xffffu)), wi = (float)__builtin_bit_cast(_Float16, (unsigned short)(w >> 16));
                const float a = vr[r], b = vi[r];
                vr[r] = a * wr + b * wi; vi[r] = b * wr - a * wi;
            }
            {
                const bf16x8 vrB = hm_pack(vr, 0), viB = hm_pack(vi, 0);
                xr[nt] = HM_MFMA(g0.r, vrB, xr[nt]); xr[nt] = HM_MFMA(g0.i, viB, xr[nt]);
                xi[nt] = HM_MFMA(g0.r, viB, xi[nt]); xi[nt] = HM_MFMA(g0.n, vrB, xi[nt]);
            }
            {
                const bf16x8 vrB = hm_pack(vr, 1), viB = hm_pack(vi, 1);
                xr[nt] = HM_MFMA(g1.r, vrB, xr[nt]); xr[nt] = HM_MFMA(g1.i, viB, xr[nt]);
                xi[nt] = HM_MFMA(g1.r, viB, xi[nt]); xi[nt] = HM_MFMA(g1.n, vrB, xi[nt]);
            }
            asm volatile("" ::: "memory");
        }
    }
    asm volatile("s_waitcnt lgkmcnt(0)" ::: "memory");
#pragma unroll
    for (int nt = 0; nt < 2; ++nt)
#pragma unroll
        for (int r = 0; r < 16; ++r) {
            const int n1 = (r & 3) + 8 * (r >> 2) + 4 * h, off = n1 * HM_RS + (32 * nt + r32) * 2;
            *(LAS unsigned short*)(PR + off) = f2bf(xr[nt][r]); *(LAS unsigned short*)(PI + off) = f2bf(xi[nt][r]);
        }
}
__device__ __forceinline__ void hm_init_tables(LAS unsigned char* lds, int tid) {
    for (int i = tid; i < 4096; i += NTHREADS) {
        const int a = i >> 6, b = i & 63; float s, c; sincospif(-(float)((a * b) & 63) * (1.f / 32.f), &s, &c);
        LAS unsigned short* fp = (LAS unsigned short*)(lds + HM_FT + a * HM_FRS + b * 2);
        fp[0] = f2bf(c); fp[HM_FTBL / 2] = f2bf(s); fp[HM_FTBL] = f2bf(-s);
        float s2, c2; sincospif(-(float)i * (1.f / 2048.f), &s2, &c2);
        const _Float16 ch_ = (_Float16)c2, sh_ = (_Float16)s2;
        ((LAS unsigned*)(lds + HM_WT))[i] = (unsigned)__builtin_bit_cast(unsigned short, ch_) | ((unsigned)__builtin_bit_cast(unsigned short, sh_) << 16);
    }
}
__device__ __forceinline__ void hm_spec_wave(const LAS unsigned char* lds, int lane, int cc, int c1, float scale, float dd, f32x2* dst) {
    const int r32 = lane & 31, h = lane >> 5, k1 = 32 * c1 + r32;
    const LAS unsigned char* PR = lds + HM_STG + cc * (64 * HM_RS);
    const LAS unsigned char* FT = lds + HM_FT; const LAS unsigned* WT = (const LAS unsigned*)(lds + HM_WT);
    const int trow0 = 8 * h + ((lane & 15) >> 2), tcol0 = 16 * ((lane >> 4) & 1) + 4 * (lane & 3);
    bf16x8 yrB[4], yiB[4];
#pragma unroll
    for (int rt = 0; rt < 2; ++rt) {
        f32x16 yr, yi;
#pragma unroll
        for (int r = 0; r < 16; ++r) { yr[r] = 0.f; yi[r] = 0.f; }
#pragma unroll
        for (int ks = 0; ks < 4; ++ks) {
            const bf16x8 aR = hm_ld_tr(PR + (16 * ks + trow0) * HM_RS + (32 * rt + tcol0) * 2);
            const LAS unsigned char* fp = FT + k1 * HM_FRS + (16 * ks + 8 * h) * 2;
            const bf16x8 bFr = hm_ld2(fp, 8), bFi = hm_ld2(fp + HM_FTBL, 8);
            yr = HM_MFMA(aR, bFr, yr); yi = HM_MFMA(aR, bFi, yi);
            asm volatile("" ::: "memory");
        }
#pragma unroll
        for (int r = 0; r < 16; ++r) {
            const int n2 = 32 * rt + (r & 3) + 8 * (r >> 2) + 4 * h;
            const unsigned w = WT[k1 * n2];
            const float wr = (float)__builtin_bit_cast(_Float16, (unsigned short)(w & 0xffffu)), wi = (float)__builtin_bit_cast(_Float16, (unsigned short)(w >> 16));
            const float a = yr[r], b = yi[r];
            yr[r] = a * wr - b * wi; yi[r] = a * wi + b * wr;
        }
#pragma unroll
        for (int s = 0; s < 2; ++s) { yrB[2 * rt + s] = hm_pack(yr, s); yiB[2 * rt + s] = hm_pack(yi, s); }
    }
#pragma unroll
    for (int kt = 0; kt < 2; ++kt) {
        f32x16 zr, zi;
#pragma unroll
        for (int r = 0; r < 16; ++r) { zr[r] = 0.f; zi[r] = 0.f; }
#pragma unroll
        for (int q = 0; q < 4; ++q) {
            const HmF3 f = hm_ldf(FT + (32 * kt + r32) * HM_FRS + (16 * q + 4 * h) * 2, 16);
            zr = HM_MFMA(f.r, yrB[q], zr); zr = HM_MFMA(f.n, yiB[q], zr);
            zi = HM_MFMA(f.i, yrB[q], zi); zi = HM_MFMA(f.r, yiB[q], zi);
            asm volatile("" ::: "memory");
        }
#pragma unroll
        for (int r = 0; r < 16; ++r) {
            const int k2 = 32 * kt + (r & 3) + 8 * (r >> 2) + 4 * h;
            dst[k2 * 64 + k1] = (f32x2){zr[r] * scale + dd, zi[r] * scale};
        }
    }
}
constexpr int HM_W3L = HM_END + 128;
static_assert(HM_W3L + 32 * HM_FRS <= LDS_BARST, "spectra lds");
__device__ __forceinline__ void spectra_phase(const Frame& F, int l) {
    const Params& P = *F.P; unsigned char* ws = P.ws + opaque_zero(); const int tid = F.tid, lane = F.lane, r32 = lane & 31, h = lane >> 5;
    LAS unsigned char* lds = F.lds; LAS float* red = (LAS float*)(lds + HM_END);
    hm_init_tables(lds, tid);
    const bf16_t* H2B = (const bf16_t*)(ws + CTL_H2) + (size_t)l * SEQ * 64;
    const float* w3 = P.in[I_FW3] + (size_t)l * 64 * 2048;
    f32x2* spec = (f32x2*)(ws + WS_S);
    const float min_decay = logf(0.01f) / 1.5f, max_decay = logf(0.01f) / 0.3f;
    for (int it = F.bid; it < 256; it += F.G) {
        const int o = it >> 7, c0 = (it & 127) * 4;
        { const int row = tid >> 6, j = tid & 63;
          *(LAS unsigned short*)(lds + HM_W3L + row * HM_FRS + j * 2) = f2bf(w3[(size_t)j * 2048 + (o * 2 + (row >> 2)) * 512 + c0 + (row & 3)]);
#pragma unroll
          for (int k = 0; k < 3; ++k) { const int e = tid + 512 * k; *(LAS unsigned short*)(lds + HM_W3L + (8 + (e >> 6)) * HM_FRS + (e & 63) * 2) = 0; } }
        __syncthreads();
        bf16x8 wA[4];
#pragma unroll
        for (int ks = 0; ks < 4; ++ks) wA[ks] = hm_ld2(lds + HM_W3L + r32 * HM_FRS + (16 * ks + 8 * h) * 2, 8);
        float dl[4];
#pragma unroll
        for (int cc = 0; cc < 4; ++cc) dl[cc] = fabsf(min_decay + (max_decay - min_decay) * ((float)(c0 + cc) / 511.f));
        float ss[4] = {0.f, 0.f, 0.f, 0.f};
#pragma unroll 2
        for (int tt = F.wave; tt < 64; tt += 8) {
            const int t = 32 * tt + r32;
            const bf16_t* hp = H2B + (size_t)t * 64 + 8 * h;
            f32x16 d;
#pragma unroll
            for (int r = 0; r < 16; ++r) d[r] = 0.f;
            bf16x8 hb[4];
#pragma unroll
            for (int ks = 0; ks < 4; ++ks) hb[ks] = *(const bf16x8*)(hp + 16 * ks);
#pragma unroll
            for (int ks = 0; ks < 4; ++ks) d = HM_MFMA(wA[ks], hb[ks], d);
            const float tn = (float)t / (float)(SEQ - 1);
#pragma unroll
            for (int cc = 0; cc < 4; ++cc) {
                float v = d[cc] * expf(-tn * dl[cc]);
                const float other = __shfl_xor(v, 32);
                LAS unsigned char* PR = lds + HM_STG + cc * (64 * HM_RS);
                int n;
                if (t == 0) { if (h == 0) { v += other; n = 0; } else { v = 0.f; n = 2048; } }
                else n = h ? 4096 - t : t;
                *(LAS unsigned short*)(PR + (n >> 6) * HM_RS + (n & 63) * 2) = f2bf(v);
                ss[cc] += v * v;
            }
        }
#pragma unroll
        for (int cc = 0; cc < 4; ++cc) ss[cc] = wave_sum(ss[cc]);
        if (lane == 0) *(LAS f32x4*)(red + F.wave * 4) = (f32x4){ss[0], ss[1], ss[2], ss[3]};
        __syncthreads();
        {
            const int cc = F.wave & 3, c = c0 + cc;
            float tot = 0.f;
#pragma unroll
            for (int w = 0; w < 8; ++w) tot += red[w * 4 + cc];
            const float scale = rsqrtf(tot + RMS_EPS) * (1.f / 4096.f);
            const float dd = P.in[I_HYD][(l * 2 + o) * 512 + c] * (1.f / 4096.f);
            hm_spec_wave(lds, lane, cc, F.wave >> 2, scale, dd, spec + (size_t)(o * 512 + c) * 4096);
        }
        __syncthreads();
    }
}

__device__ __forceinline__ int hm_addr(int ch, int pl, int t) { return ((ch * 2 + pl) * 32 + (t >> 6)) * HM_RS + (t & 63) * 2; }
template <int MODE> __device__ __forceinline__ void hm_elem_pass(const Frame& F, LAS unsigned char* lds, const bf16_t* HY, int b0, int coff, const float* cw, const float* cb, bf16_t* outp, int c0) {
    const int tid = F.tid, b = tid >> 8, t0 = (tid & 255) * 8;
    const bf16_t* rp = HY + ((size_t)(coff >> 3) * MTOK + (size_t)(b0 + b) * SEQ + t0) * 8;
    u32x4 x[10];
    const u32x4 z4 = {0u, 0u, 0u, 0u};
    x[0] = (t0 > 0) ? *(const u32x4*)(rp - 8) : z4;
#pragma unroll
    for (int i = 0; i < 8; ++i) x[1 + i] = *(const u32x4*)(rp + 8 * i);
    x[9] = (t0 + 8 < SEQ) ? *(const u32x4*)(rp + 64) : z4;
    u32x4 res[8];
#pragma unroll
    for (int kp = 0; kp < 4; ++kp) {
        const float wl0 = cw[coff + 2 * kp], wl1 = cw[1536 + coff + 2 * kp], wl2 = cw[2 * 1536 + coff + 2 * kp], bl = cb[coff + 2 * kp];
        const float wh0 = cw[coff + 2 * kp + 1], wh1 = cw[1536 + coff + 2 * kp + 1], wh2 = cw[2 * 1536 + coff + 2 * kp + 1], bh = cb[coff + 2 * kp + 1];
        float lo[8], hi[8];
#pragma unroll
        for (int i = 0; i < 8; ++i) {
            lo[i] = bflo(x[i][kp]) * wl0 + bflo(x[i + 1][kp]) * wl1 + bflo(x[i + 2][kp]) * wl2 + bl;
            hi[i] = bfhi(x[i][kp]) * wh0 + bfhi(x[i + 1][kp]) * wh1 + bfhi(x[i + 2][kp]) * wh2 + bh;
        }
        if (MODE != 0) {
            const u32x4 pl = *(const LAS u32x4*)(lds + HM_STG + hm_addr(2 * kp, b, t0)), ph = *(const LAS u32x4*)(lds + HM_STG + hm_addr(2 * kp + 1, b, t0));
#pragma unroll
            for (int i = 0; i < 4; ++i) { lo[2 * i] *= bflo(pl[i]); lo[2 * i + 1] *= bfhi(pl[i]); hi[2 * i] *= bflo(ph[i]); hi[2 * i + 1] *= bfhi(ph[i]); }
        }
        res[2 * kp] = (u32x4){pk2(lo[0], lo[1]), pk2(lo[2], lo[3]), pk2(lo[4], lo[5]), pk2(lo[6], lo[7])};
        res[2 * kp + 1] = (u32x4){pk2(hi[0], hi[1]), pk2(hi[2], hi[3]), pk2(hi[4], hi[5]), pk2(hi[6], hi[7])};
    }
    if (MODE == 2) {
#pragma unroll
        for (int i = 0; i < 8; ++i) {
            u32x4 w;
#pragma unroll
            for (int kp = 0; kp < 4; ++kp) {
                const unsigned a = res[2 * kp][i >> 1], c = res[2 * kp + 1][i >> 1];
                w[kp] = (i & 1) ? ((a >> 16) | (c & 0xffff0000u)) : ((a & 0xffffu) | (c << 16));
            }
            *(u32x4*)(outp + ((size_t)(b0 + b) * SEQ + t0 + i) * 512 + c0) = w;
        }
    } else {
#pragma unroll
        for (int k = 0; k < 8; ++k) *(LAS u32x4*)(lds + HM_STG + hm_addr(k, b, t0)) = res[k];
    }
    __syncthreads();
}
__device__ __forceinline__ void gate_rows_i8(const Frame& F, int wv, int nw, size_t rowss_off) {
    const Params& P = *F.P; unsigned char* ws = P.ws + opaque_zero(); const int lane = F.lane;
    const float* rowss = (const float*)(ws + rowss_off); float* fct = (float*)(ws + CTL_FCTA);
    for (int m0 = wv; m0 < MTOK; m0 += 4 * nw) {
        u32x4 v[4][2];
#pragma unroll
        for (int r = 0; r < 4; ++r) { const int m = m0 + r * nw; if (m < MTOK) { const u32x4* xr = (const u32x4*)(ws + WS_XB + (size_t)m * DM * 2) + lane; v[r][0] = xr[0]; v[r][1] = xr[64]; } }
#pragma unroll
        for (int r = 0; r < 4; ++r) { const int m = m0 + r * nw; if (m < MTOK) {
            float f[16];
#pragma unroll
            for (int h = 0; h < 2; ++h) { const u32x4 w = v[r][h]; f[8 * h + 0] = bflo(w.x); f[8 * h + 1] = bfhi(w.x); f[8 * h + 2] = bflo(w.y); f[8 * h + 3] = bfhi(w.y);
                f[8 * h + 4] = bflo(w.z); f[8 * h + 5] = bfhi(w.z); f[8 * h + 6] = bflo(w.w); f[8 * h + 7] = bfhi(w.w); }
            float mx = 0.f;
#pragma unroll
            for (int e = 0; e < 16; ++e) mx = fmaxf(mx, fabsf(f[e]));
#pragma unroll
            for (int o = 32; o > 0; o >>= 1) mx = fmaxf(mx, __shfl_xor(mx, o));
            const float sc = mx > 0.f ? 127.f / mx : 0.f;
            u32x2* o8 = (u32x2*)(ws + WS_XB8 + (size_t)m * DM) + lane;
#pragma unroll
            for (int h = 0; h < 2; ++h)
                o8[64 * h] = (u32x2){pack_b0(q8(f[8 * h] * sc), q8(f[8 * h + 1] * sc), q8(f[8 * h + 2] * sc), q8(f[8 * h + 3] * sc)), pack_b0(q8(f[8 * h + 4] * sc), q8(f[8 * h + 5] * sc), q8(f[8 * h + 6] * sc), q8(f[8 * h + 7] * sc))};
            if (lane == 0) { const f32x4 q = *(const f32x4*)(rowss + (size_t)m * 4);
                *(f32x4*)(fct + (size_t)m * 4) = (f32x4){rsqrtf(((q[0] + q[1]) + (q[2] + q[3])) * (1.f / DM) + RMS_EPS) * mx * (1.f / 127.f), 0.f, 0.f, 0.f}; }
        } }
    }
}
__device__ __forceinline__ void p5_prep(const Frame& F, int l) {
    gate_rows_i8(F, F.bid * 8 + F.wave, F.G * 8, WS_ROWSSB);
}
__device__ __forceinline__ void hyena_phase(const Frame& F, int l) {
    const Params& P = *F.P; unsigned char* ws = P.ws + opaque_zero(); const int tid = F.tid;
    LAS unsigned char* lds = F.lds;
    hm_init_tables(lds, tid);
    const bf16_t* HY = (const bf16_t*)(ws + G_HY); bf16_t* OB = (bf16_t*)(ws + WS_OB);
    const f32x2* spec = (const f32x2*)(ws + WS_S);
    const float* cw = P.in[I_CONVW] + (size_t)l * 3 * 1536; const float* cb = P.in[I_CONVB] + (size_t)l * 1536;
    for (int it = F.bid; it < 256; it += F.G) {
        const int combo = (it & 7) * 4 + (it >> 6), bp = combo >> 3, cg = (combo & 7) * 8 + ((it >> 3) & 7), b0 = 2 * bp, c0 = 8 * cg;
        hm_elem_pass<0>(F, lds, HY, b0, c0, cw, cb, nullptr, c0);
        hm_conv_wave(lds, F.lane, F.wave, spec + (size_t)(c0 + F.wave) * 4096);
        __syncthreads();
        hm_elem_pass<1>(F, lds, HY, b0, 512 + c0, cw, cb, nullptr, c0);
        hm_conv_wave(lds, F.lane, F.wave, spec + (size_t)(512 + c0 + F.wave) * 4096);
        __syncthreads();
        hm_elem_pass<2>(F, lds, HY, b0, 1024 + c0, cw, cb, OB, c0);
    }
}

template <int KW, int DV, bool WINDOW>
__device__ __forceinline__ void attn_core(LAS unsigned char* lds, int tid, const bf16_t* Qg, int ldq, const bf16_t* Kb, int ldk, const bf16_t* Vb, int ldv,
                                          int q0, int t_lo, int t_hi, float m_init, float l_init, int kcol, f32x16 (&o)[DV / 32], float& m_out, float& l_out) {
    constexpr int KSTR = (KW + 8) * 2, VSTR = (DV == 128) ? 320 : 192, KCH = KW / 8, VCH = DV / 8, NK = 64 * KCH / NTHREADS, NV = 64 * VCH / NTHREADS;
    constexpr int KBUF = 64 * KSTR, VBUF = 64 * VSTR, VOFF = 2 * KBUF;
    const int lane = tid & 63, wave = tid >> 6, w4 = wave & 3, r32 = lane & 31, h = lane >> 5;
    const int qrow = q0 + 32 * w4 + r32;
    bf16x8 qf[4];
#pragma unroll
    for (int ds = 0; ds < 4; ++ds) qf[ds] = *(const bf16x8*)(Qg + (size_t)qrow * ldq + 16 * ds + 8 * h);
#pragma unroll
    for (int db = 0; db < DV / 32; ++db)
#pragma unroll
        for (int r = 0; r < 16; ++r) o[db][r] = 0.f;
    float m = m_init, l = l_init;
    u32x4 kreg[NK], vreg[NV];
    auto kload = [&](int t) {
#pragma unroll
        for (int i = 0; i < NK; ++i) { const int c = tid + NTHREADS * i, row = c / KCH, ch = c % KCH; kreg[i] = *(const u32x4*)(Kb + (size_t)(64 * t + row) * ldk + ch * 8); }
    };
    auto vload = [&](int t) {
#pragma unroll
        for (int i = 0; i < NV; ++i) { const int c = tid + NTHREADS * i, row = c / VCH, ch = c % VCH; vreg[i] = *(const u32x4*)(Vb + (size_t)(64 * t + row) * ldv + ch * 8); }
    };
    auto kstore = [&](int buf) {
#pragma unroll
        for (int i = 0; i < NK; ++i) { const int c = tid + NTHREADS * i, row = c / KCH, ch = c % KCH; *(LAS u32x4*)(lds + buf * KBUF + row * KSTR + ch * 16) = kreg[i]; }
    };
    auto vstore = [&](int buf) {
#pragma unroll
        for (int i = 0; i < NV; ++i) { const int c = tid + NTHREADS * i, row = c / VCH, ch = c % VCH; *(LAS u32x4*)(lds + VOFF + buf * VBUF + row * VSTR + ch * 16) = vreg[i]; }
    };
    auto qk = [&](int buf, f32x16& S0, f32x16& S1) {
#pragma unroll
        for (int r = 0; r < 16; ++r) { S0[r] = 0.f; S1[r] = 0.f; }
        const LAS unsigned char* kb = lds + buf * KBUF + r32 * KSTR + (kcol + 8 * h) * 2;
#pragma unroll
        for (int ds = 0; ds < 4; ++ds) {
            const bf16x8 k0 = *(const LAS bf16x8*)(kb + ds * 32);
            const bf16x8 k1 = *(const LAS bf16x8*)(kb + 32 * KSTR + ds * 32);
            S0 = __builtin_amdgcn_mfma_f32_32x32x16_bf16(k0, qf[ds], S0, 0, 0, 0);
            S1 = __builtin_amdgcn_mfma_f32_32x32x16_bf16(k1, qf[ds], S1, 0, 0, 0);
        }
    };
    kload(t_lo); vload(t_lo); kstore(0); vstore(0);
    if (t_lo < t_hi) kload(t_lo + 1);
    __syncthreads();
    f32x16 Sa0, Sa1, Sb0, Sb1;
    qk(0, Sa0, Sa1);
    if (t_lo < t_hi) kstore(1);
    __syncthreads();
    auto step = [&](int t, f32x16& S0, f32x16& S1, f32x16& N0, f32x16& N1) {
        const int i = t - t_lo, vcur = i & 1, knext = (i + 1) & 1;
        if (t + 2 <= t_hi) kload(t + 2);
        if (t + 1 <= t_hi) { vload(t + 1); qk(knext, N0, N1); }
        if (WINDOW) {
            const int kbase = 64 * t + 4 * h - qrow;
#pragma unroll
            for (int r = 0; r < 16; ++r) {
                const int d0 = kbase + (r & 3) + 8 * (r >> 2), d1 = d0 + 32;
                if (d0 > 128 || d0 < -128) S0[r] = -1e30f;
                if (d1 > 128 || d1 < -128) S1[r] = -1e30f;
            }
        }
        float mx0 = fmaxf(fmaxf(S0[0], S0[1]), S0[2]), mx1 = fmaxf(fmaxf(S1[0], S1[1]), S1[2]);
#pragma unroll
        for (int r = 3; r < 15; r += 2) { mx0 = fmaxf(fmaxf(mx0, S0[r]), S0[r + 1]); mx1 = fmaxf(fmaxf(mx1, S1[r]), S1[r + 1]); }
        float mx = fmaxf(fmaxf(mx0, S0[15]), fmaxf(mx1, S1[15]));
        mx = fmaxf(mx, __shfl_xor(mx, 32));
        if (__any(mx > m + 6.0f)) {
            const float mnew = fmaxf(m, mx);
            const float alpha = __builtin_amdgcn_exp2f(m - mnew);
            m = mnew; l *= alpha;
#pragma unroll
            for (int db = 0; db < DV / 32; ++db)
#pragma unroll
                for (int r = 0; r < 16; ++r) o[db][r] *= alpha;
        }
        float ps0 = 0.f, ps1 = 0.f, ps2 = 0.f, ps3 = 0.f;
#pragma unroll
        for (int r = 0; r < 16; r += 2) {
            S0[r] = __builtin_amdgcn_exp2f(S0[r] - m); S0[r + 1] = __builtin_amdgcn_exp2f(S0[r + 1] - m); S1[r] = __builtin_amdgcn_exp2f(S1[r] - m); S1[r + 1] = __builtin_amdgcn_exp2f(S1[r + 1] - m);
            ps0 += S0[r]; ps1 += S0[r + 1]; ps2 += S1[r]; ps3 += S1[r + 1];
        }
        l += (ps0 + ps1) + (ps2 + ps3);
        bf16x8 pf[2][2];
#pragma unroll
        for (int s = 0; s < 2; ++s) {
            u32x4 w0, w1;
            w0.x = pk2(S0[8 * s + 0], S0[8 * s + 1]); w0.y = pk2(S0[8 * s + 2], S0[8 * s + 3]); w0.z = pk2(S0[8 * s + 4], S0[8 * s + 5]); w0.w = pk2(S0[8 * s + 6], S0[8 * s + 7]);
            w1.x = pk2(S1[8 * s + 0], S1[8 * s + 1]); w1.y = pk2(S1[8 * s + 2], S1[8 * s + 3]); w1.z = pk2(S1[8 * s + 4], S1[8 * s + 5]); w1.w = pk2(S1[8 * s + 6], S1[8 * s + 7]);
            pf[0][s] = __builtin_bit_cast(bf16x8, w0); pf[1][s] = __builtin_bit_cast(bf16x8, w1);
        }
        const LAS unsigned char* vb = lds + VOFF + vcur * VBUF + (4 * h + ((lane & 15) >> 2)) * VSTR + (16 * ((lane >> 4) & 1) + 4 * (lane & 3)) * 2;
#pragma unroll
        for (int kh = 0; kh < 2; ++kh)
#pragma unroll
            for (int s = 0; s < 2; ++s)
#pragma unroll
                for (int db = 0; db < DV / 32; ++db) {
                    const LAS unsigned char* p = vb + (32 * kh + 16 * s) * VSTR + db * 64;
                    const s16x4 lo4 = __builtin_amdgcn_ds_read_tr16_b64_v4i16((LAS s16x4*)p);
                    const s16x4 hi4 = __builtin_amdgcn_ds_read_tr16_b64_v4i16((LAS s16x4*)(p + 8 * VSTR));
                    const bf16x8 vf = {lo4[0], lo4[1], lo4[2], lo4[3], hi4[0], hi4[1], hi4[2], hi4[3]};
                    o[db] = __builtin_amdgcn_mfma_f32_32x32x16_bf16(vf, pf[kh][s], o[db], 0, 0, 0);
                }
        if (t + 2 <= t_hi) kstore(i & 1);
        if (t + 1 <= t_hi) vstore((i + 1) & 1);
        __syncthreads();
    };
    int t = t_lo;
    for (; t + 1 <= t_hi; t += 2) { step(t, Sa0, Sa1, Sb0, Sb1); step(t + 1, Sb0, Sb1, Sa0, Sa1); }
    if (t <= t_hi) step(t, Sa0, Sa1, Sb0, Sb1);
    m_out = m; l_out = l;
}

constexpr int ATT_CMB = 75776;
template <int WHICH> __device__ __forceinline__ void attn_phase(const Frame& F, int l) {
    const Params& P = *F.P; unsigned char* ws = P.ws + opaque_zero(); const int tid = F.tid, lane = F.lane, wave = F.wave, g = wave >> 2, w4 = wave & 3, r32 = lane & 31, h = lane >> 5;
    if constexpr (WHICH == 0) {
        const bf16_t* QC = (const bf16_t*)(ws + WS_QC); const bf16_t* KC = (const bf16_t*)(ws + G_KC); const bf16_t* VC = (const bf16_t*)(ws + G_VC); bf16_t* OC = (bf16_t*)(ws + WS_QC);
        const float lam = ((const float*)(ws + CTL_LAM))[l];
        const float lam_init = 0.8f - 0.6f * expf(-0.3f * (float)l);
        const float* subln = P.in[I_SUBLN] + l * 128;
        for (int u = F.bid; u < 512; u += F.G) {
            const int b = u >> 6, head = (u >> 4) & 3, qblk = u & 15, q0 = qblk * 128;
            const size_t rb = (size_t)b * SEQ;
            f32x16 o[4]; float m, lsum;
            attn_core<128, 128, false>(F.lds, tid, QC + rb * 512 + head * 128 + g * 64, 512, KC + rb * 512 + head * 128, 512, VC + rb * 512 + head * 128, 512,
                                       q0, 0, 31, -1e30f, 0.f, g * 64, o, m, lsum);
            lsum += __shfl_xor(lsum, 32);
            const float inv = 1.f / lsum;
            LAS f32x4* cmb = (LAS f32x4*)(F.lds + ATT_CMB);
            if (g == 1) {
#pragma unroll
                for (int db = 0; db < 4; ++db)
#pragma unroll
                    for (int rq = 0; rq < 4; ++rq) cmb[((w4 * 16 + db * 4 + rq) * 64) + lane] = (f32x4){o[db][4 * rq] * inv, o[db][4 * rq + 1] * inv, o[db][4 * rq + 2] * inv, o[db][4 * rq + 3] * inv};
            }
            __syncthreads();
            if (g == 0 && !F.dry) {
                float ss = 0.f;
#pragma unroll
                for (int db = 0; db < 4; ++db)
#pragma unroll
                    for (int rq = 0; rq < 4; ++rq) {
                        const f32x4 o2 = cmb[((w4 * 16 + db * 4 + rq) * 64) + lane];
#pragma unroll
                        for (int i = 0; i < 4; ++i) { const float v = o[db][4 * rq + i] * inv - lam * o2[i]; o[db][4 * rq + i] = v; ss += v * v; }
                    }
                ss += __shfl_xor(ss, 32);
                const float rn = rsqrtf(ss * (1.f / 128.f) + RMS_EPS) * (1.f - lam_init);
                const int qrow = q0 + 32 * w4 + r32;
                bf16_t* op = OC + (rb + qrow) * 512 + head * 128;
#pragma unroll
                for (int db = 0; db < 4; ++db)
#pragma unroll
                    for (int rp = 0; rp < 2; ++rp) {
                        u32x2 w[2];
#pragma unroll
                        for (int k = 0; k < 2; ++k) { const int rq = 2 * rp + k, d = 32 * db + 8 * rq + 4 * h; const f32x4 sg = *(const f32x4*)(subln + d);
                            w[k].x = pk2(o[db][4 * rq] * rn * sg[0], o[db][4 * rq + 1] * rn * sg[1]); w[k].y = pk2(o[db][4 * rq + 2] * rn * sg[2], o[db][4 * rq + 3] * rn * sg[3]); }
                        { auto r = __builtin_amdgcn_permlane32_swap(w[0].x, w[1].x, false, false); w[0].x = r[0]; w[1].x = r[1]; }
                        { auto r = __builtin_amdgcn_permlane32_swap(w[0].y, w[1].y, false, false); w[0].y = r[0]; w[1].y = r[1]; }
                        *(u32x4*)(op + 32 * db + 16 * rp + 8 * h) = (u32x4){w[0].x, w[0].y, w[1].x, w[1].y};
                    }
            }
        }
    }
    if constexpr (WHICH == 1) {
        const bf16_t* QA = (const bf16_t*)(ws + WS_QA); const bf16_t* KA = (const bf16_t*)(ws + G_KA); const bf16_t* VA = (const bf16_t*)(ws + G_VA); bf16_t* OA = (bf16_t*)(ws + WS_QA);
        const float* sink = P.in[I_SINK] + l * 8;
        for (int u = F.bid; u < 512; u += F.G) {
            const int b = u >> 6, kvh = (u >> 5) & 1, qblk = (u >> 1) & 15, hp = u & 1, q0 = qblk * 128;
            const int qh = kvh * 4 + hp * 2 + g;
            const size_t rb = (size_t)b * SEQ;
            int t_lo = (q0 - 128) / 64; if (t_lo < 0) t_lo = 0;
            int t_hi = (q0 + 255) / 64; if (t_hi > 31) t_hi = 31;
            f32x16 o[2]; float m, lsum;
            attn_core<64, 64, true>(F.lds, tid, QA + rb * 512 + qh * 64, 512, KA + rb * 128 + kvh * 64, 128, VA + rb * 128 + kvh * 64, 128,
                                    q0, t_lo, t_hi, sink[qh] * LOG2E, (h == 0) ? 1.f : 0.f, 0, o, m, lsum);
            lsum += __shfl_xor(lsum, 32);
            const float inv = 1.f / lsum;
            const int qrow = q0 + 32 * w4 + r32;
            bf16_t* op = OA + (rb + qrow) * 512 + qh * 64;
            if (!F.dry)
#pragma unroll
            for (int db = 0; db < 2; ++db)
#pragma unroll
                for (int rp = 0; rp < 2; ++rp) {
                    u32x2 w[2];
#pragma unroll
                    for (int k = 0; k < 2; ++k) { const int rq = 2 * rp + k;
                        w[k].x = pk2(o[db][4 * rq] * inv, o[db][4 * rq + 1] * inv); w[k].y = pk2(o[db][4 * rq + 2] * inv, o[db][4 * rq + 3] * inv); }
                    { auto r = __builtin_amdgcn_permlane32_swap(w[0].x, w[1].x, false, false); w[0].x = r[0]; w[1].x = r[1]; }
                    { auto r = __builtin_amdgcn_permlane32_swap(w[0].y, w[1].y, false, false); w[0].y = r[0]; w[1].y = r[1]; }
                    *(u32x4*)(op + 32 * db + 16 * rp + 8 * h) = (u32x4){w[0].x, w[0].y, w[1].x, w[1].y};
                }
        }
    }
}

__device__ __forceinline__ void p1_inproj(const Frame& F, int l) {
    const Params& P = *F.P; unsigned char* ws = P.ws + opaque_zero();
    pg8::Gemm g{(const bf16_t*)(ws + WS_XB), (const bf16_t*)(ws + W_IN), MTOK, NMAIN, DM, 0, 0};
    pg8::StaticOrder S; S.init(MTOK, NMAIN, F.G, F.bid);
    EpiInProj E{nullptr, (const float*)(ws + WS_ROWSSA), (const unsigned*)(ws + CTL_COS), (const unsigned*)(ws + CTL_SIN) + l * 128,
                (bf16_t*)(ws + WS_QA), (bf16_t*)(ws + G_KA), (bf16_t*)(ws + G_VA), (bf16_t*)(ws + WS_QC), (bf16_t*)(ws + G_KC), (bf16_t*)(ws + G_VC), (bf16_t*)(ws + G_HY)};
    pg8::Acc acc;
    {
        const int U = (MTOK / 256) * (NMAIN / 256), R = (U + F.G - 1) / F.G; int ns = R * F.G - U, si = F.bid - (F.G - ns);
        if (ns == 0) { ns = F.G; si = F.bid; }
        if (si >= 0 && !FUSE_XQ(F)) gate_rows_i8(F, si * 8 + F.wave, ns * 8, WS_ROWSSA);
        __syncthreads();
    }
    pg8::gemm_phase<EpiInProj, pg8::StaticOrder, true, true, true>(F.lds, F.tid, g, S, E, acc);
}
__device__ __forceinline__ void p3_merge(const Frame& F, int l) {
    const Params& P = *F.P; unsigned char* ws = P.ws + opaque_zero();
    pg8::ChainOrder3 S; S.S.init(MTOK, DM, F.G, F.bid);
    {
        pg8::Gemm g{(const bf16_t*)(ws + WS_XB8), (const bf16_t*)(ws + W_IN + (size_t)NMAIN * DM * 2), MTOK, DM, DM, 0, (size_t)DM * DM};
        EpiGate E{nullptr, nullptr, F.tid, (const float*)(ws + CTL_FCTA), (const float*)(ws + CS_G), (u32x4*)(ws + WS_G)};
        pg8::Acc acc;
        pg8::gemm_phase<EpiGate, pg8::ChainOrder3, true, true, true, false, true>(F.lds, F.tid, g, S, E, acc);
    }
    {
        pg8::Gemm g{(const bf16_t*)(ws + WS_QA), (const bf16_t*)(ws + W_OA), MTOK, DM, 512, (size_t)16 * MiB, (size_t)DM * 512 * 2};
        EpiMerge E{F.tid, (const u32x4*)(ws + WS_G), (bf16_t*)(ws + WS_S)};
        pg8::Acc acc;
        pg8::gemm_phase<EpiMerge, pg8::ChainOrder3, true, true, true>(F.lds, F.tid, g, S, E, acc);
    }
}
__device__ __forceinline__ void p4_wout(const Frame& F, int l) {
    const Params& P = *F.P; unsigned char* ws = P.ws + opaque_zero();
    pg8::Gemm g{(const bf16_t*)(ws + WS_S), (const bf16_t*)(ws + W_OUT), MTOK, DM, DM, 0, 0};
    pg8::StaticOrder S; S.init(MTOK, DM, F.G, F.bid);
    const bool fuse = FUSE_XQ(F);
    EpiResid<false> E{(bf16_t*)(ws + WS_XB), P.out, (float*)(ws + WS_ROWSSB), F.dry, (LAS float*)(F.lds + pg8::STAGE_BYTES), F.tid,
                      fuse ? ws + WS_XB8 : nullptr, (float*)(ws + CTL_FCTA), (unsigned long long*)(ws + WS_XSLOT), (unsigned*)(ws + CTL_BAR) + CTLW_XQCNT, (unsigned*)(ws + CTL_BAR), 16u * (unsigned)(2 * l + 1)};
    pg8::Acc acc;
    pg8::gemm_phase<EpiResid<false>, pg8::StaticOrder, true, true, true>(F.lds, F.tid, g, S, E, acc);
}
__device__ __forceinline__ void p5_ffn_up(const Frame& F, int l) {
    const Params& P = *F.P; unsigned char* ws = P.ws + opaque_zero();
    pg8::Gemm g{(const bf16_t*)(ws + WS_XB8), (const bf16_t*)(ws + W_13), MTOK, 2 * DFF, DM, 0, 0};
    pg8::TailSplitOrder S; S.init(MTOK, 2 * DFF, F.G, F.bid);
    EpiSwiGLU E{nullptr, nullptr, (const float*)(ws + CTL_FCTA), (const float*)(ws + CS_13), (bf16_t*)(ws + WS_G), F.dry && (P.pad == 12)};
    pg8::Acc acc;
    pg8::gemm_phase<EpiSwiGLU, pg8::TailSplitOrder, true, true, true, true, true>(F.lds, F.tid, g, S, E, acc);
}
template <int L> __device__ __forceinline__ void p6_ffn_down(const Frame& F) {
    const Params& P = *F.P; unsigned char* ws = P.ws + opaque_zero();
    pg8::Gemm g{(const bf16_t*)(ws + WS_G), (const bf16_t*)(ws + W_2), MTOK, DM, DFF, 0, 0};
    pg8::StaticOrder S; S.init(MTOK, DM, F.G, F.bid);
    constexpr bool FINAL = (L + 1 >= DEPTH);
    const bool fuse = FUSE_XQ(F);
    EpiResid<FINAL> E{(bf16_t*)(ws + WS_XB), P.out, (float*)(ws + WS_ROWSSA), F.dry, (LAS float*)(F.lds + pg8::STAGE_BYTES), F.tid,
                      fuse ? ws + WS_XB8 : nullptr, (float*)(ws + CTL_FCTA), (unsigned long long*)(ws + WS_XSLOT), (unsigned*)(ws + CTL_BAR) + CTLW_XQCNT, (unsigned*)(ws + CTL_BAR), 16u * (unsigned)(2 * L + 2)};
    pg8::Acc acc;
    pg8::gemm_phase<EpiResid<FINAL>, pg8::StaticOrder, true, true, true>(F.lds, F.tid, g, S, E, acc);
}

constexpr int PH_PER_LAYER = 8, NPHASE = PH_PER_LAYER * DEPTH;
#define PH_IN(k) (P.lo <= (k) && (k) < P.hi)
#define PH_FRAME() do { int t_ = threadIdx.x; asm volatile("" : "+v"(t_)); F.tid = t_; F.lane = t_ & 63; F.wave = __builtin_amdgcn_readfirstlane(t_ >> 6); \
                        int b_ = blockIdx.x; asm volatile("" : "+s"(b_)); F.bid = b_; } while (0)
#define PH_SEAM(k) do { if (PH_IN(k) && PH_IN((k) + 1)) { if (P.coop) { xcd_barrier(xbar); if (P.pad == 11) xcd_barrier(xbar); } } __syncthreads(); } while (0)
#define PH_RUN(code, call) do { const int nrep_ = (P.pad == (code)) ? 2 : 1; for (int rep_ = 0; rep_ < nrep_; ++rep_) { PH_FRAME(); F.dry = (rep_ + 1 < nrep_); call; __syncthreads(); } } while (0)
template <int L> __device__ __forceinline__ void run_layer(Frame& F, const Params& P, cg::grid_group& grid, const XcdBarrier& xbar) {
    constexpr int B = PH_PER_LAYER * L;
    if (PH_IN(B + 0)) { PH_RUN(1, (p0_weights(F, L), (L == 0 ? p0_misc(F) : (void)0))); }
    PH_SEAM(B + 0);
    if (PH_IN(B + 1)) { PH_RUN(2, spectra_phase(F, L)); PH_RUN(3, p1_inproj(F, L)); }
    PH_SEAM(B + 1);
    if (PH_IN(B + 2)) { PH_RUN(4, hyena_phase(F, L)); PH_RUN(5, attn_phase<0>(F, L)); PH_RUN(6, attn_phase<1>(F, L)); }
    PH_SEAM(B + 2);
    if (PH_IN(B + 3)) { PH_RUN(7, p3_merge(F, L)); }
    PH_SEAM(B + 3);
    if (PH_IN(B + 4)) { PH_RUN(8, p4_wout(F, L)); }
    PH_SEAM(B + 4);
    if (!FUSE_XQ(F)) { if (PH_IN(B + 5)) { PH_RUN(14, p5_prep(F, L)); } PH_SEAM(B + 5); }
    if (PH_IN(B + 6)) { PH_RUN((P.pad == 12 ? 12 : 9), p5_ffn_up(F, L)); }
    PH_SEAM(B + 6);
    if (PH_IN(B + 7)) { PH_RUN(10, p6_ffn_down<L>(F)); }
    PH_SEAM(B + 7);
}
__global__ void __launch_bounds__(NTHREADS, 2) mega_fwd(Params P) {
    extern __shared__ __attribute__((aligned(16))) unsigned char lds_raw[];
    cg::grid_group grid = cg::this_grid();
    Frame F;
    F.lds = (LAS unsigned char*)lds_raw;
    F.G = gridDim.x; F.P = &P;
    volatile LAS unsigned* bst = (volatile LAS unsigned*)(F.lds + LDS_BARST);
    if (threadIdx.x < 4) bst[threadIdx.x] = 0u;
    __syncthreads();
    XcdBarrier xbar; xbar.bar = (unsigned*)(P.ws + CTL_BAR); xbar.x = 0; xbar.st = bst;
    if (P.coop) xbar = xcd_barrier_post((unsigned*)(P.ws + CTL_BAR), bst);
    if (P.coop == 2) grid.sync();
    run_layer<0>(F, P, grid, xbar);
    run_layer<1>(F, P, grid, xbar);
}

#ifndef PROBE_CODE
#define PROBE_CODE 0
#endif
#ifndef N_LAUNCH_MODE
#define N_LAUNCH_MODE 1
#endif
extern "C" void kernel_launch(void* const* d_in, const int* in_sizes, int n_in, void* d_out, int out_size, void* d_ws, size_t ws_size, hipStream_t stream) {
    static int grid = 0;
    if (grid == 0) {
        int dev = 0, cus = 0, per_cu = 0;
        if (hipGetDevice(&dev) != hipSuccess || hipDeviceGetAttribute(&cus, hipDeviceAttributeMultiprocessorCount, dev) != hipSuccess) { fprintf(stderr, "kernel_launch: device query failed\n"); grid = -1; return; }
        if (hipFuncSetAttribute((const void*)mega_fwd, hipFuncAttributeMaxDynamicSharedMemorySize, LDS_BYTES) != hipSuccess) { fprintf(stderr, "kernel_launch: hipFuncSetAttribute failed\n"); grid = -1; return; }
        if (hipOccupancyMaxActiveBlocksPerMultiprocessor(&per_cu, (const void*)mega_fwd, NTHREADS, LDS_BYTES) != hipSuccess || per_cu < 1) { fprintf(stderr, "kernel_launch: occupancy query failed (%d)\n", per_cu); per_cu = 1; }
        (void)hipGetLastError();
        if (per_cu > 1) per_cu = 1;
        grid = cus * per_cu;
        if (n_in != 31 || ws_size < WS_END) fprintf(stderr, "kernel_launch: unexpected n_in %d / ws_size %zu (need %zu)\n", n_in, ws_size, (size_t)WS_END);
    }
    if (grid < 0) return;
    Params p{};
    for (int i = 0; i < 31; ++i) p.in[i] = (const float*)d_in[i];
    p.out = (float*)d_out; p.ws = (unsigned char*)d_ws;
#if N_LAUNCH_MODE == 1
    p.lo = 0; p.hi = NPHASE; p.coop = 1; p.pad = PROBE_CODE;
    if (hipMemsetAsync((char*)d_ws + CTL_BAR, 0, CTL_BAR_BYTES, stream) != hipSuccess) { fprintf(stderr, "kernel_launch: memset of barrier words failed\n"); return; }
    void* args[] = {&p};
    hipError_t e = hipLaunchCooperativeKernel((const void*)mega_fwd, dim3(grid), dim3(NTHREADS), args, LDS_BYTES, stream);
    if (e != hipSuccess) fprintf(stderr, "cooperative launch failed: %s (grid %d)\n", hipGetErrorString(e), grid);
#else
    for (int ph = 0; ph < NPHASE; ++ph) {
        p.lo = ph; p.hi = ph + 1; p.coop = 0;
        hipLaunchKernelGGL(mega_fwd, dim3(grid), dim3(NTHREADS), LDS_BYTES, stream, p);
    }
#endif
}
```

Baseline: 1.457 ms.

## Split input projection into int8 and bf16 parts, store hyena spectra as bf16, tweak barriers

The input projection is split in two. Most columns (attention Q/K/V and part of the Hyena input) now run as an int8 GEMM with per-column scales, and the remaining columns stay bf16. The Hyena filter spectra are stored as packed bf16 instead of float2, and their loads are split across the two k-tiles. For layer 1 the weight preparation is rescheduled, the layer seam barrier is removed and the tail of the weight transpose is overlapped with the int8 GEMM. Smaller changes use permlane32 swaps for cross-half reductions, write-through stores for gate scratch, and move the acquire fence in the XCD barrier. Int8 quantisation of the projection and bf16 spectra reduce precision.

Measured after the change: 1.365 ms. 1.07x faster.

```diff
diff --git a/kernel.hip b/kernel.hip
--- a/kernel.hip
+++ b/kernel.hip
@@ -95,6 +95,7 @@
 #pragma unroll
     for (int k = 0; k < 8; ++k) rs[k] = rsqrtf(((q[k][0] + q[k][1]) + (q[k][2] + q[k][3])) * (1.f / DM) + RMS_EPS);
 }
+__device__ __forceinline__ void st16_wt(void* p, u32x4 v) { asm volatile("global_store_dwordx4 %0, %1, off sc1" :: "v"(p), "v"(v) : "memory"); }
 __device__ __forceinline__ int crow(int r, int hi) { return (r & 3) + 8 * (r >> 2) + 4 * hi; }
 
 namespace pg8 {
@@ -273,13 +274,14 @@
 #define XB_SPIN(cond, bar) do { unsigned _sp = 0; while (cond) { __builtin_amdgcn_s_sleep(1); \
     if ((++_sp & 255u) == 0u) { if (xb_ld(&(bar)[XB_TMO])) break; if (_sp > XB_SPIN_CAP) { atomicAdd(&(bar)[XB_TMO], 1u); break; } } } } while (0)
 __device__ __forceinline__ unsigned q8(float t) { return __builtin_bit_cast(unsigned, __builtin_amdgcn_fmed3f(t, -127.f, 127.f) + 12582912.f); }
-struct EpiInProj {
-    static constexpr bool PERM = true, RS_LDS = true, CS_LDS = false;
-    LAS const float* rsl;
-    const float* rowss; const unsigned* csT; const unsigned* gp;
+template <bool I8> struct EpiInProj {
+    static constexpr bool PERM = true, RS_LDS = true, CS_LDS = I8;
+    LAS const float* rsl; LAS const float* csl;
+    const float* rowss; const float* cs; int pn0; const unsigned* csT; const unsigned* gp;
     bf16_t *QA, *KA, *VA, *QC, *KC, *VC, *HY;
+    __device__ __forceinline__ const float* cs_ptr(const pg8::Unit& u) const { return cs + u.pn * 256; }
     __device__ __forceinline__ bool operator()(pg8::Acc& acc, const pg8::Unit& u, int wr, int wc, int fr, int fq) const {
-        const int g = 4 * u.pn + wc;
+        const int g = 4 * (u.pn + pn0) + wc;
         int kind, ld, hd, gty = 0; bf16_t* dst;
         if (g < 8)       { kind = 2; dst = QA; ld = 512; hd = g; gty = 0; }
         else if (g < 10) { kind = 1; dst = KA; ld = 128; hd = g - 8; gty = 1; }
@@ -290,7 +292,25 @@
         else             { kind = 0; dst = HY; ld = 1536; hd = g - 36; }
         const int col0 = 64 * hd + 8 * fq;
         const float qs = (kind == 2) ? QSCALE : 1.f;
-        float rs8[8]; rows_rstd8_lds(rsl, fr, rs8);
+        float rs8[8];
+        if constexpr (I8) {
+#pragma unroll
+            for (int k = 0; k < 8; ++k) rs8[k] = rsl[(k >> 2) * 256 + ((k & 3) * 16 + fr) * 4];
+            f32x4 cq[2][2];
+#pragma unroll
+            for (int bj = 0; bj < 2; ++bj)
+#pragma unroll
+                for (int n = 0; n < 2; ++n) cq[bj][n] = *(const LAS f32x4*)(csl + bj * 128 + wc * 32 + 8 * fq + 4 * n);
+#pragma unroll
+            for (int ai = 0; ai < 2; ++ai)
+#pragma unroll
+                for (int bj = 0; bj < 2; ++bj)
+#pragma unroll
+                    for (int m = 0; m < 4; ++m)
+#pragma unroll
+                        for (int n = 0; n < 2; ++n) { const pg8::i32x4v t = __builtin_bit_cast(pg8::i32x4v, acc[ai][bj][m][n]);
+                            acc[ai][bj][m][n] = (f32x4){(float)t[0], (float)t[1], (float)t[2], (float)t[3]} * cq[bj][n]; }
+        } else rows_rstd8_lds(rsl, fr, rs8);
         const int rowb = u.pm * 256 + wr * 64 + fr;
         if (kind == 0) {
 #pragma unroll
@@ -392,7 +412,7 @@
                     pw[bj * 2 + 1] = pack_b0(gate_q(v1[0] * rs), gate_q(v1[1] * rs), gate_q(v1[2] * rs), gate_q(v1[3] * rs));
                 }
                 u32x4 w; w.x = pw[0]; w.y = pw[1]; w.z = pw[2]; w.w = pw[3];
-                scr[(size_t)(ai * 4 + m) * 512] = w;
+                st16_wt(scr + (size_t)(ai * 4 + m) * 512, w);
             }
         return false;
     }
@@ -570,6 +590,7 @@
     if (threadIdx.x == 0) {
         unsigned* bar = b.bar;
         __builtin_amdgcn_s_waitcnt(0);
+        __builtin_amdgcn_fence(__ATOMIC_ACQUIRE, "agent");
         unsigned nloc = b.st[0], nx = b.st[1];
         if (nloc == 0u) { xcd_barrier_complete(bar, b.x, nloc, nx); b.st[0] = nloc; b.st[1] = nx; }
         const unsigned old = xb_add(&bar[XB_XSUB(b.x)], 1u);
@@ -581,12 +602,10 @@
             const unsigned tg = og / nx;
             if (og + 1u == (tg + 1u) * nx) xb_add(&bar[XB_TOPGEN], 1u);
             else XB_SPIN(xb_ld(&bar[XB_TOPGEN]) == tg, bar);
-            __builtin_amdgcn_fence(__ATOMIC_ACQUIRE, "agent");
             xb_add(&bar[XB_XGEN(b.x)], 1u);
             asm volatile("s_waitcnt vmcnt(0)" ::: "memory");
         } else {
             XB_SPIN(xb_ld(&bar[XB_XGEN(b.x)]) == gen, bar);
-            __builtin_amdgcn_fence(__ATOMIC_ACQUIRE, "agent");
             asm volatile("s_waitcnt vmcnt(0)" ::: "memory");
         }
     }
@@ -718,27 +737,31 @@
     if (g < 36) return 3328 + 64 * (g - 28);
     return 768 + 64 * (g - 36);
 }
-__device__ __forceinline__ void p0_weights(const Frame& F, int l) {
+__device__ __forceinline__ void p0_weights(const Frame& F, int l, int part = -1, int w2_wv = -1, int w2_nw = 0) {
     const Params& P = *F.P;
     LAS float* scr = (LAS float*)(F.lds + F.wave * 16640);
     const int gw = F.bid * 8 + F.wave, NGW = F.G * 8;
     unsigned char* ws = P.ws + opaque_zero();
     const float* w_in = P.in[I_WIN] + (size_t)l * DM * INC;
     const float* n1g = P.in[I_N1G] + l * DM; const float* n2g = P.in[I_N2G] + l * DM;
-    constexpr int NCG = 48 + 88;
-    for (int it = F.G - 1 - F.bid; it < NCG; it += F.G) {
+    constexpr int NCG = 44 + 48 + 88;
+    if (part != 1) for (int it0 = F.G - 1 - F.bid; it0 < NCG; it0 += F.G) {
+        if (it0 < 44) { const int g = it0, d0 = 256 * (g >> 2) + 32 * (g & 3);
+            colgroup_i8(F, w_in, INC, inproj_base(g), ws + W_IN, d0, d0 + 128, n1g, (float*)(ws + CS_IN)); continue; }
+        const int it = it0 - 44;
         if (it < 48) colgroup_i8(F, w_in, INC, NMAIN + 64 * it, ws + W_IN + (size_t)NMAIN * DM * 2, 64 * it, 64 * it + 32, n1g, (float*)(ws + CS_G));
         else { const int r = it - 48, which = r / 44, c = 64 * (r % 44), d0 = 256 * (c >> 7) + 128 * which + (c & 127);
             colgroup_i8(F, P.in[which ? I_FFW3 : I_FFW1] + (size_t)l * DM * DFF, DFF, c, ws + W_13, d0, d0 + 32, n2g, (float*)(ws + CS_13)); }
     }
-    constexpr int N1 = 60 * 16, N2 = 0, N3 = 3 * 128, N4 = 256, N5 = 0, N6 = 44 * 16;
+    constexpr int N1 = 16 * 16, N2 = 0, N3 = 3 * 128, N4 = 256, N5 = 0, N6 = 44 * 16;
     constexpr int NIT = N1 + N2 + N3 + N4 + N5 + N6;
-    const int nfree = F.G - NCG, pw0 = nfree > 0 ? gw : gw, pstride = nfree > 0 ? nfree * 8 : NGW;
+    const int nfree = (part == 1) ? 0 : F.G - NCG, pstride = nfree > 0 ? nfree * 8 : NGW;
     if (nfree > 0 && F.bid >= nfree) return;
-    for (int it = pw0; it < NIT; it += pstride) {
+    const int it_lo = (part == 1) ? NIT - N6 : 0, it_hi = (part == 0) ? NIT - N6 : NIT;
+    for (int it = it_lo + ((part == 1 && w2_wv >= 0) ? w2_wv : gw); it < it_hi; it += ((part == 1 && w2_wv >= 0) ? w2_nw : pstride)) {
         int r = it;
-        if (r < N1) { const int g = r / 16, kb = r % 16; const int d0 = 256 * (g >> 2) + 32 * (g & 3);
-            transpose_item(w_in, INC, 64 * kb, inproj_base(g), (bf16_t*)(ws + W_IN), DM, d0, d0 + 128, n1g, scr, F.lane); continue; }
+        if (r < N1) { const int g = 44 + r / 16, kb = r % 16; const int d0 = 256 * (g >> 2) + 32 * (g & 3) - 2816;
+            transpose_item(w_in, INC, 64 * kb, inproj_base(g), (bf16_t*)(ws + W_IN + 3 * MiB), DM, d0, d0 + 128, n1g, scr, F.lane); continue; }
         r -= N1;
         r -= N2;
         if (r < N3) { const int w = r / 128, q = r % 128, cb = q / 8, kb = q % 8;
@@ -905,7 +928,7 @@
 #define HM_MFMA(a, b, c) __builtin_amdgcn_mfma_f32_32x32x16_bf16(a, b, c, 0, 0, 0)
 struct HmF3 { bf16x8 r, i, n; };
 __device__ __forceinline__ HmF3 hm_ldf(const LAS unsigned char* fp, int off2) { HmF3 f; f.r = hm_ld2(fp, off2); f.i = hm_ld2(fp + HM_FTBL, off2); f.n = hm_ld2(fp + 2 * HM_FTBL, off2); return f; }
-__device__ __forceinline__ void hm_conv_wave(LAS unsigned char* lds, int lane, int ch, const f32x2* H) {
+__device__ __forceinline__ void hm_conv_wave(LAS unsigned char* lds, int lane, int ch, const unsigned* H) {
     const int r32 = lane & 31, h = lane >> 5;
     LAS unsigned char* PR = lds + HM_STG + (ch * 2) * HM_PLANE; LAS unsigned char* PI = PR + HM_PLANE;
     const LAS unsigned char* FT = lds + HM_FT; const LAS unsigned* WT = (const LAS unsigned*)(lds + HM_WT);
@@ -953,14 +976,15 @@
             }
         }
         bf16x8 zrA[4], ziA[4];
+        unsigned hv0[16], hv1[16];
 #pragma unroll
         for (int kt = 0; kt < 2; ++kt) {
             f32x16 zr, zi;
 #pragma unroll
             for (int r = 0; r < 16; ++r) { zr[r] = 0.f; zi[r] = 0.f; }
-            f32x2 hv[16];
-#pragma unroll
-            for (int r = 0; r < 16; ++r) hv[r] = H[(32 * kt + (r & 3) + 8 * (r >> 2) + 4 * h) * 64 + k1];
+            if (kt == 0) {
+#pragma unroll
+                for (int r = 0; r < 16; ++r) hv0[r] = H[((r & 3) + 8 * (r >> 2) + 4 * h) * 64 + k1]; }
             const LAS unsigned char* fb = FT + (32 * kt + r32) * HM_FRS + 4 * h * 2;
             HmF3 f = hm_ldf(fb, 16);
 #pragma unroll
@@ -971,10 +995,14 @@
                 asm volatile("" ::: "memory");
                 f = fn;
             }
+            if (kt == 0) {
+#pragma unroll
+                for (int r = 0; r < 16; ++r) hv1[r] = H[(32 + (r & 3) + 8 * (r >> 2) + 4 * h) * 64 + k1]; }
 #pragma unroll
             for (int r = 0; r < 16; ++r) {
-                const float a = zr[r], b = zi[r];
-                zr[r] = a * hv[r].x - b * hv[r].y; zi[r] = a * hv[r].y + b * hv[r].x;
+                const unsigned hw = kt ? hv1[r] : hv0[r];
+                const float a = zr[r], b = zi[r], hx = bflo(hw), hy = bfhi(hw);
+                zr[r] = a * hx - b * hy; zi[r] = a * hy + b * hx;
             }
 #pragma unroll
             for (int s = 0; s < 2; ++s) { zrA[2 * kt + s] = hm_pack(zr, s); ziA[2 * kt + s] = hm_pack(zi, s); }
@@ -1037,7 +1065,7 @@
         ((LAS unsigned*)(lds + HM_WT))[i] = (unsigned)__builtin_bit_cast(unsigned short, ch_) | ((unsigned)__builtin_bit_cast(unsigned short, sh_) << 16);
     }
 }
-__device__ __forceinline__ void hm_spec_wave(const LAS unsigned char* lds, int lane, int cc, int c1, float scale, float dd, f32x2* dst) {
+__device__ __forceinline__ void hm_spec_wave(const LAS unsigned char* lds, int lane, int cc, int c1, float scale, float dd, unsigned* dst) {
     const int r32 = lane & 31, h = lane >> 5, k1 = 32 * c1 + r32;
     const LAS unsigned char* PR = lds + HM_STG + cc * (64 * HM_RS);
     const LAS unsigned char* FT = lds + HM_FT; const LAS unsigned* WT = (const LAS unsigned*)(lds + HM_WT);
@@ -1082,7 +1110,7 @@
 #pragma unroll
         for (int r = 0; r < 16; ++r) {
             const int k2 = 32 * kt + (r & 3) + 8 * (r >> 2) + 4 * h;
-            dst[k2 * 64 + k1] = (f32x2){zr[r] * scale + dd, zi[r] * scale};
+            dst[k2 * 64 + k1] = pk2(zr[r] * scale + dd, zi[r] * scale);
         }
     }
 }
@@ -1094,7 +1122,7 @@
     hm_init_tables(lds, tid);
     const bf16_t* H2B = (const bf16_t*)(ws + CTL_H2) + (size_t)l * SEQ * 64;
     const float* w3 = P.in[I_FW3] + (size_t)l * 64 * 2048;
-    f32x2* spec = (f32x2*)(ws + WS_S);
+    unsigned* spec = (unsigned*)(ws + WS_S);
     const float min_decay = logf(0.01f) / 1.5f, max_decay = logf(0.01f) / 0.3f;
     for (int it = F.bid; it < 256; it += F.G) {
         const int o = it >> 7, c0 = (it & 127) * 4;
@@ -1234,7 +1262,7 @@
     LAS unsigned char* lds = F.lds;
     hm_init_tables(lds, tid);
     const bf16_t* HY = (const bf16_t*)(ws + G_HY); bf16_t* OB = (bf16_t*)(ws + WS_OB);
-    const f32x2* spec = (const f32x2*)(ws + WS_S);
+    const unsigned* spec = (const unsigned*)(ws + WS_S);
     const float* cw = P.in[I_CONVW] + (size_t)l * 3 * 1536; const float* cb = P.in[I_CONVB] + (size_t)l * 1536;
     for (int it = F.bid; it < 256; it += F.G) {
         const int combo = (it & 7) * 4 + (it >> 6), bp = combo >> 3, cg = (combo & 7) * 8 + ((it >> 3) & 7), b0 = 2 * bp, c0 = 8 * cg;
@@ -1248,6 +1276,8 @@
     }
 }
 
+__device__ __forceinline__ float hmax32(float v) { const unsigned b = __builtin_bit_cast(unsigned, v); auto r = __builtin_amdgcn_permlane32_swap(b, b, false, false); return fmaxf(__builtin_bit_cast(float, (unsigned)r[0]), __builtin_bit_cast(float, (unsigned)r[1])); }
+__device__ __forceinline__ float hsum32(float v) { const unsigned b = __builtin_bit_cast(unsigned, v); auto r = __builtin_amdgcn_permlane32_swap(b, b, false, false); return __builtin_bit_cast(float, (unsigned)r[0]) + __builtin_bit_cast(float, (unsigned)r[1]); }
 template <int KW, int DV, bool WINDOW>
 __device__ __forceinline__ void attn_core(LAS unsigned char* lds, int tid, const bf16_t* Qg, int ldq, const bf16_t* Kb, int ldk, const bf16_t* Vb, int ldv,
                                           int q0, int t_lo, int t_hi, float m_init, float l_init, int kcol, f32x16 (&o)[DV / 32], float& m_out, float& l_out) {
@@ -1316,7 +1346,7 @@
 #pragma unroll
         for (int r = 3; r < 15; r += 2) { mx0 = fmaxf(fmaxf(mx0, S0[r]), S0[r + 1]); mx1 = fmaxf(fmaxf(mx1, S1[r]), S1[r + 1]); }
         float mx = fmaxf(fmaxf(mx0, S0[15]), fmaxf(mx1, S1[15]));
-        mx = fmaxf(mx, __shfl_xor(mx, 32));
+        mx = hmax32(mx);
         if (__any(mx > m + 6.0f)) {
             const float mnew = fmaxf(m, mx);
             const float alpha = __builtin_amdgcn_exp2f(m - mnew);
@@ -1372,13 +1402,15 @@
         const float lam = ((const float*)(ws + CTL_LAM))[l];
         const float lam_init = 0.8f - 0.6f * expf(-0.3f * (float)l);
         const float* subln = P.in[I_SUBLN] + l * 128;
-        for (int u = F.bid; u < 512; u += F.G) {
+        for (int u0 = F.bid, rnd = 0; u0 < 512; u0 += F.G, ++rnd) {
+            int u = u0;
+            if (F.G == 256) { const int x = F.bid & 7, j = F.bid >> 3, bh = 4 * x + 2 * rnd + (j >> 4); u = bh * 16 + (j & 15); }
             const int b = u >> 6, head = (u >> 4) & 3, qblk = u & 15, q0 = qblk * 128;
             const size_t rb = (size_t)b * SEQ;
             f32x16 o[4]; float m, lsum;
             attn_core<128, 128, false>(F.lds, tid, QC + rb * 512 + head * 128 + g * 64, 512, KC + rb * 512 + head * 128, 512, VC + rb * 512 + head * 128, 512,
                                        q0, 0, 31, -1e30f, 0.f, g * 64, o, m, lsum);
-            lsum += __shfl_xor(lsum, 32);
+            lsum = hsum32(lsum);
             const float inv = 1.f / lsum;
             LAS f32x4* cmb = (LAS f32x4*)(F.lds + ATT_CMB);
             if (g == 1) {
@@ -1398,7 +1430,7 @@
 #pragma unroll
                         for (int i = 0; i < 4; ++i) { const float v = o[db][4 * rq + i] * inv - lam * o2[i]; o[db][4 * rq + i] = v; ss += v * v; }
                     }
-                ss += __shfl_xor(ss, 32);
+                ss = hsum32(ss);
                 const float rn = rsqrtf(ss * (1.f / 128.f) + RMS_EPS) * (1.f - lam_init);
                 const int qrow = q0 + 32 * w4 + r32;
                 bf16_t* op = OC + (rb + qrow) * 512 + head * 128;
@@ -1429,7 +1461,7 @@
             f32x16 o[2]; float m, lsum;
             attn_core<64, 64, true>(F.lds, tid, QA + rb * 512 + qh * 64, 512, KA + rb * 128 + kvh * 64, 128, VA + rb * 128 + kvh * 64, 128,
                                     q0, t_lo, t_hi, sink[qh] * LOG2E, (h == 0) ? 1.f : 0.f, 0, o, m, lsum);
-            lsum += __shfl_xor(lsum, 32);
+            lsum = hsum32(lsum);
             const float inv = 1.f / lsum;
             const int qrow = q0 + 32 * w4 + r32;
             bf16_t* op = OA + (rb + qrow) * 512 + qh * 64;
@@ -1450,20 +1482,35 @@
     }
 }
 
+constexpr int NIN8 = 2816, NIN16 = NMAIN - NIN8;
+constexpr size_t W_IN16 = W_IN + 3 * MiB;
 __device__ __forceinline__ void p1_inproj(const Frame& F, int l) {
     const Params& P = *F.P; unsigned char* ws = P.ws + opaque_zero();
-    pg8::Gemm g{(const bf16_t*)(ws + WS_XB), (const bf16_t*)(ws + W_IN), MTOK, NMAIN, DM, 0, 0};
-    pg8::StaticOrder S; S.init(MTOK, NMAIN, F.G, F.bid);
-    EpiInProj E{nullptr, (const float*)(ws + WS_ROWSSA), (const unsigned*)(ws + CTL_COS), (const unsigned*)(ws + CTL_SIN) + l * 128,
-                (bf16_t*)(ws + WS_QA), (bf16_t*)(ws + G_KA), (bf16_t*)(ws + G_VA), (bf16_t*)(ws + WS_QC), (bf16_t*)(ws + G_KC), (bf16_t*)(ws + G_VC), (bf16_t*)(ws + G_HY)};
-    pg8::Acc acc;
     {
-        const int U = (MTOK / 256) * (NMAIN / 256), R = (U + F.G - 1) / F.G; int ns = R * F.G - U, si = F.bid - (F.G - ns);
+        pg8::Gemm g{(const bf16_t*)(ws + WS_XB), (const bf16_t*)(ws + W_IN16), MTOK, NIN16, DM, 0, 0};
+        pg8::StaticOrder S; S.init(MTOK, NIN16, F.G, F.bid);
+        EpiInProj<false> E{nullptr, nullptr, (const float*)(ws + WS_ROWSSA), nullptr, NIN8 / 256, (const unsigned*)(ws + CTL_COS), (const unsigned*)(ws + CTL_SIN) + l * 128,
+                    (bf16_t*)(ws + WS_QA), (bf16_t*)(ws + G_KA), (bf16_t*)(ws + G_VA), (bf16_t*)(ws + WS_QC), (bf16_t*)(ws + G_KC), (bf16_t*)(ws + G_VC), (bf16_t*)(ws + G_HY)};
+        pg8::Acc acc;
+        pg8::gemm_phase<EpiInProj<false>, pg8::StaticOrder, true, true, true>(F.lds, F.tid, g, S, E, acc);
+    }
+}
+__device__ __forceinline__ void p1_inproj8(const Frame& F, int l, bool w2_tail = false) {
+    const Params& P = *F.P; unsigned char* ws = P.ws + opaque_zero();
+    {
+        pg8::Gemm g{(const bf16_t*)(ws + WS_XB8), (const bf16_t*)(ws + W_IN), MTOK, NIN8, DM, 0, 0};
+        pg8::StaticOrder S; S.init(MTOK, NIN8, F.G, F.bid);
+        EpiInProj<true> E{nullptr, nullptr, (const float*)(ws + CTL_FCTA), (const float*)(ws + CS_IN), 0, (const unsigned*)(ws + CTL_COS), (const unsigned*)(ws + CTL_SIN) + l * 128,
+                    (bf16_t*)(ws + WS_QA), (bf16_t*)(ws + G_KA), (bf16_t*)(ws + G_VA), (bf16_t*)(ws + WS_QC), (bf16_t*)(ws + G_KC), (bf16_t*)(ws + G_VC), (bf16_t*)(ws + G_HY)};
+        pg8::Acc acc;
+        pg8::gemm_phase<EpiInProj<true>, pg8::StaticOrder, true, true, true, false, true>(F.lds, F.tid, g, S, E, acc);
+    }
+    if (w2_tail) {
+        const int U = (MTOK / 256) * (NIN8 / 256), R = (U + F.G - 1) / F.G; int ns = R * F.G - U, si = F.bid - (F.G - ns);
         if (ns == 0) { ns = F.G; si = F.bid; }
-        if (si >= 0 && !FUSE_XQ(F)) gate_rows_i8(F, si * 8 + F.wave, ns * 8, WS_ROWSSA);
         __syncthreads();
-    }
-    pg8::gemm_phase<EpiInProj, pg8::StaticOrder, true, true, true>(F.lds, F.tid, g, S, E, acc);
+        if (si >= 0) p0_weights(F, l, 1, si * 8 + F.wave, ns * 8);
+    }
 }
 __device__ __forceinline__ void p3_merge(const Frame& F, int l) {
     const Params& P = *F.P; unsigned char* ws = P.ws + opaque_zero();
@@ -1519,9 +1566,19 @@
 #define PH_RUN(code, call) do { const int nrep_ = (P.pad == (code)) ? 2 : 1; for (int rep_ = 0; rep_ < nrep_; ++rep_) { PH_FRAME(); F.dry = (rep_ + 1 < nrep_); call; __syncthreads(); } } while (0)
 template <int L> __device__ __forceinline__ void run_layer(Frame& F, const Params& P, cg::grid_group& grid, const XcdBarrier& xbar) {
     constexpr int B = PH_PER_LAYER * L;
-    if (PH_IN(B + 0)) { PH_RUN(1, (p0_weights(F, L), (L == 0 ? p0_misc(F) : (void)0))); }
-    PH_SEAM(B + 0);
-    if (PH_IN(B + 1)) { PH_RUN(2, spectra_phase(F, L)); PH_RUN(3, p1_inproj(F, L)); }
+    const bool split = P.coop && FUSE_XQ(F) && P.lo == 0 && P.hi == NPHASE;
+    if (L > 0 && split) {
+        PH_RUN(1, p0_weights(F, L, 0));
+        PH_RUN(2, spectra_phase(F, L));
+        xcd_barrier(xbar); __syncthreads();
+        PH_RUN(3, p1_inproj(F, L)); PH_RUN(17, p1_inproj8(F, L, true));
+    } else {
+        if (PH_IN(B + 0)) { PH_RUN(1, (p0_weights(F, L, split ? 0 : -1), (L == 0 ? p0_misc(F) : (void)0))); }
+        PH_SEAM(B + 0);
+        if (PH_IN(B + 1)) {
+            if (!FUSE_XQ(F)) { PH_RUN(16, gate_rows_i8(F, F.bid * 8 + F.wave, F.G * 8, WS_ROWSSA)); if (P.coop) xcd_barrier(xbar); __syncthreads(); }
+            PH_RUN(2, spectra_phase(F, L)); PH_RUN(3, p1_inproj(F, L)); PH_RUN(17, p1_inproj8(F, L, split)); }
+    }
     PH_SEAM(B + 1);
     if (PH_IN(B + 2)) { PH_RUN(4, hyena_phase(F, L)); PH_RUN(5, attn_phase<0>(F, L)); PH_RUN(6, attn_phase<1>(F, L)); }
     PH_SEAM(B + 2);
@@ -1533,7 +1590,8 @@
     if (PH_IN(B + 6)) { PH_RUN((P.pad == 12 ? 12 : 9), p5_ffn_up(F, L)); }
     PH_SEAM(B + 6);
     if (PH_IN(B + 7)) { PH_RUN(10, p6_ffn_down<L>(F)); }
-    PH_SEAM(B + 7);
+    if (L + 1 < DEPTH && split) { __syncthreads(); }
+    else PH_SEAM(B + 7);
 }
 __global__ void __launch_bounds__(NTHREADS, 2) mega_fwd(Params P) {
     extern __shared__ __attribute__((aligned(16))) unsigned char lds_raw[];
```
